# Kernel optimization log

Measured on AMD Instinct MI355X. Metric: run time of the kernel, lower is better.

## Reference

```python
"""Two consecutive layers of a conditioned hybrid decoder trunk with parallel head groups (Hymba-style).

Each layer: adaLN-modulated pre-RMSNorm -> ONE combined input projection whose columns are split among
four token-mixer head groups (short gated conv, stick-breaking attention, MoBA block-sparse attention with
QK-norm + rotary, Conformer convolution module) -> concatenation -> ONE output projection -> gated residual;
then adaLN-modulated pre-RMSNorm -> squared-ReLU MLP -> gated residual. All mixers are causal.

Inputs:
  x          (BATCH, SEQ, D_MODEL) float32   residual stream
  c          (BATCH, D_MODEL)      float32   per-sequence conditioning vector
  positions  (BATCH, SEQ)          int32     absolute positions (rotary)
  per-layer parameters stacked on a leading DEPTH axis
Output:
  (BATCH, SEQ, D_MODEL)
"""
import math
import jax, jax.numpy as jnp
from jax import lax

D_MODEL = 1024
BATCH = 8
SEQ = 8192
DEPTH = 2

N_MIXERS = 4
GROUP_WIDTH = D_MODEL // N_MIXERS
MIX_WIDTH = N_MIXERS * GROUP_WIDTH
HEAD_DIM = 64
N_HEADS = GROUP_WIDTH // HEAD_DIM
IN_WIDTH = 11 * GROUP_WIDTH
SHORT_CONV_WIDTH = 3
CONFORMER_CONV_WIDTH = 31
SB_Q_BLOCK = 128
MOBA_BLOCK = 256
MOBA_TOPK = 3
MOBA_Q_CHUNK = 64
ROPE_THETA = 10000.0
D_FF = 4 * D_MODEL
EPS = 1e-6


def rms_norm(x, g):
    xf = x.astype(jnp.float32)
    y = xf * lax.rsqrt(jnp.mean(xf * xf, axis=-1, keepdims=True) + EPS)
    return (y * g.astype(jnp.float32)).astype(x.dtype)


def layer_norm(x, g, b):
    xf = x.astype(jnp.float32)
    mu = jnp.mean(xf, axis=-1, keepdims=True)
    var = jnp.mean(jnp.square(xf - mu), axis=-1, keepdims=True)
    y = (xf - mu) * lax.rsqrt(var + EPS)
    return (y * g.astype(jnp.float32) + b.astype(jnp.float32)).astype(x.dtype)


def causal_depthwise_conv(x, w):
    k = w.shape[0]
    ch = x.shape[-1]
    return lax.conv_general_dilated(
        x, w.astype(x.dtype)[:, None, :], window_strides=(1,), padding=[(k - 1, 0)],
        dimension_numbers=('NWC', 'WIO', 'NWC'), feature_group_count=ch)


def to_heads(t):
    b, s, _ = t.shape
    return t.reshape(b, s, N_HEADS, HEAD_DIM).transpose(0, 2, 1, 3)


def from_heads(t):
    b, h, s, d = t.shape
    return t.transpose(0, 2, 1, 3).reshape(b, s, h * d)


def apply_rope(t, positions):
    half = HEAD_DIM // 2
    inv_freq = jnp.exp(-math.log(ROPE_THETA) * jnp.arange(half, dtype=jnp.float32) / half)
    ang = positions.astype(jnp.float32)[:, None, :, None] * inv_freq
    cos, sin = jnp.cos(ang), jnp.sin(ang)
    tf = t.astype(jnp.float32)
    t1, t2 = tf[..., :half], tf[..., half:]
    return jnp.concatenate([t1 * cos - t2 * sin, t2 * cos + t1 * sin], axis=-1).astype(t.dtype)


def stick_breaking_attention(q, k, v):
    b, h, s, d = q.shape
    nq = s // SB_Q_BLOCK
    scale = 1.0 / math.sqrt(d)
    q_blocks = q.reshape(b, h, nq, SB_Q_BLOCK, d).transpose(2, 0, 1, 3, 4)
    starts = jnp.arange(nq, dtype=jnp.int32) * SB_Q_BLOCK
    kf = k.astype(jnp.float32)
    vf = v.astype(jnp.float32)
    kpos = jnp.arange(s, dtype=jnp.int32)

    def block(args):
        qi, start = args
        z = jnp.einsum('bhqd,bhkd->bhqk', qi.astype(jnp.float32), kf) * scale
        qpos = start + jnp.arange(SB_Q_BLOCK, dtype=jnp.int32)
        mask = kpos[None, :] < qpos[:, None]
        log_1mb = jnp.where(mask, jax.nn.log_sigmoid(-z), 0.0)
        suffix = lax.cumsum(log_1mb, axis=3, reverse=True) - log_1mb
        a = jnp.where(mask, jnp.exp(jax.nn.log_sigmoid(z) + suffix), 0.0)
        return jnp.einsum('bhqk,bhkd->bhqd', a, vf)

    out = lax.map(block, (q_blocks, starts))
    return out.transpose(1, 2, 0, 3, 4).reshape(b, h, s, d).astype(q.dtype)


def moba_attention(q, k, v):
    b, h, s, d = q.shape
    nb = -(-s // MOBA_BLOCK)
    pad = nb * MOBA_BLOCK - s
    kp = jnp.pad(k, ((0, 0), (0, 0), (0, pad), (0, 0)))
    vp = jnp.pad(v, ((0, 0), (0, 0), (0, pad), (0, 0)))
    k_blocks = kp.reshape(b, h, nb, MOBA_BLOCK, d)
    v_blocks = vp.reshape(b, h, nb, MOBA_BLOCK, d)
    k_mean = jnp.mean(k_blocks.astype(jnp.float32), axis=3)
    topk = min(MOBA_TOPK, nb)
    scale = 1.0 / math.sqrt(d)
    nq = s // MOBA_Q_CHUNK
    q_chunks = q.reshape(b, h, nq, MOBA_Q_CHUNK, d).transpose(2, 0, 1, 3, 4)
    starts = jnp.arange(nq, dtype=jnp.int32) * MOBA_Q_CHUNK
    bidx = jnp.arange(b)[:, None, None, None]
    hidx = jnp.arange(h)[None, :, None, None]
    block_ids = jnp.arange(nb, dtype=jnp.int32)

    def chunk(args):
        qi, start = args
        qf = qi.astype(jnp.float32)
        own = start // MOBA_BLOCK
        gate = jnp.einsum('bhqd,bhnd->bhqn', qf, k_mean)
        gate = jnp.where(block_ids < own, gate, -jnp.inf)
        _, idx = lax.top_k(gate, topk)
        sel_valid = jnp.arange(topk, dtype=jnp.int32) < own
        kg = k_blocks[bidx, hidx, idx].astype(jnp.float32)
        vg = v_blocks[bidx, hidx, idx].astype(jnp.float32)
        s_sel = jnp.einsum('bhqd,bhqnkd->bhqnk', qf, kg) * scale
        s_sel = jnp.where(sel_valid[:, None], s_sel, -jnp.inf)
        s_sel = s_sel.reshape(b, h, MOBA_Q_CHUNK, topk * MOBA_BLOCK)
        k_own = lax.dynamic_slice_in_dim(kp, own * MOBA_BLOCK, MOBA_BLOCK, axis=2).astype(jnp.float32)
        v_own = lax.dynamic_slice_in_dim(vp, own * MOBA_BLOCK, MOBA_BLOCK, axis=2).astype(jnp.float32)
        s_own = jnp.einsum('bhqd,bhkd->bhqk', qf, k_own) * scale
        qpos = start + jnp.arange(MOBA_Q_CHUNK, dtype=jnp.int32)
        kpos = own * MOBA_BLOCK + jnp.arange(MOBA_BLOCK, dtype=jnp.int32)
        s_own = jnp.where(kpos[None, :] <= qpos[:, None], s_own, -jnp.inf)
        p = jax.nn.softmax(jnp.concatenate([s_sel, s_own], axis=-1), axis=-1)
        p_sel, p_own = p[..., :topk * MOBA_BLOCK], p[..., topk * MOBA_BLOCK:]
        vg = vg.reshape(b, h, MOBA_Q_CHUNK, topk * MOBA_BLOCK, d)
        return (jnp.einsum('bhqm,bhqmd->bhqd', p_sel, vg)
                + jnp.einsum('bhqk,bhkd->bhqd', p_own, v_own))

    out = lax.map(chunk, (q_chunks, starts))
    return out.transpose(1, 2, 0, 3, 4).reshape(b, h, s, d).astype(q.dtype)


def qk_norm(t, g):
    return rms_norm(t, g)


def hybrid_layer(x, c_act, positions, w_ada, b_ada, g_norm1, w_in, w_sconv, w_cconv, b_cconv,
                 g_cln, b_cln, g_q, g_k, w_out, g_norm2, w_mlp1, w_mlp2):
    G = GROUP_WIDTH
    mod = (c_act @ w_ada + b_ada)[:, None, :]
    shift1, scale1, gate1, shift2, scale2, gate2 = jnp.split(mod, 6, axis=-1)

    hcur = rms_norm(x, g_norm1) * (1.0 + scale1) + shift1
    proj = hcur @ w_in
    sc_b, sc_c, sc_h = proj[..., 0:G], proj[..., G:2 * G], proj[..., 2 * G:3 * G]
    sb_q, sb_k, sb_v = proj[..., 3 * G:4 * G], proj[..., 4 * G:5 * G], proj[..., 5 * G:6 * G]
    mb_q, mb_k, mb_v = proj[..., 6 * G:7 * G], proj[..., 7 * G:8 * G], proj[..., 8 * G:9 * G]
    cf_a, cf_g = proj[..., 9 * G:10 * G], proj[..., 10 * G:11 * G]

    y_a = sc_b * causal_depthwise_conv(sc_c * sc_h, w_sconv)
    y_b = from_heads(stick_breaking_attention(to_heads(sb_q), to_heads(sb_k), to_heads(sb_v)))
    q = apply_rope(qk_norm(to_heads(mb_q), g_q), positions)
    k = apply_rope(qk_norm(to_heads(mb_k), g_k), positions)
    y_c = from_heads(moba_attention(q, k, to_heads(mb_v)))
    u = cf_a * jax.nn.sigmoid(cf_g)
    u = causal_depthwise_conv(u, w_cconv) + b_cconv
    y_d = jax.nn.silu(layer_norm(u, g_cln, b_cln))

    mix = jnp.concatenate([y_a, y_b, y_c, y_d], axis=-1) @ w_out
    x = x + gate1 * mix

    h2 = rms_norm(x, g_norm2) * (1.0 + scale2) + shift2
    f = jnp.square(jax.nn.relu(h2 @ w_mlp1)) @ w_mlp2
    return x + gate2 * f


def setup_inputs(seed: int = 0) -> dict:
    key = jax.random.key(seed)
    ks = jax.random.split(key, 18)
    nrm = jax.random.normal
    f32 = jnp.float32
    G = GROUP_WIDTH
    x = nrm(ks[0], (BATCH, SEQ, D_MODEL), f32)
    c = nrm(ks[1], (BATCH, D_MODEL), f32)
    offsets = jax.random.randint(ks[2], (BATCH, 1), 0, 4096, dtype=jnp.int32)
    positions = (offsets + jnp.arange(SEQ, dtype=jnp.int32)[None, :]).astype(jnp.int32)
    w_ada = nrm(ks[3], (DEPTH, D_MODEL, 6 * D_MODEL), f32) * (0.5 * D_MODEL ** -0.5)
    b_ada = 0.02 * nrm(ks[4], (DEPTH, 6 * D_MODEL), f32)
    g_norm1 = 1.0 + 0.05 * nrm(ks[5], (DEPTH, D_MODEL), f32)
    w_in = nrm(ks[6], (DEPTH, D_MODEL, IN_WIDTH), f32) * D_MODEL ** -0.5
    w_sconv = nrm(ks[7], (DEPTH, SHORT_CONV_WIDTH, G), f32) * SHORT_CONV_WIDTH ** -0.5
    w_cconv = nrm(ks[8], (DEPTH, CONFORMER_CONV_WIDTH, G), f32) * CONFORMER_CONV_WIDTH ** -0.5
    b_cconv = 0.02 * nrm(ks[9], (DEPTH, G), f32)
    g_cln = 1.0 + 0.05 * nrm(ks[10], (DEPTH, G), f32)
    b_cln = 0.02 * nrm(ks[11], (DEPTH, G), f32)
    g_q = 1.0 + 0.05 * nrm(ks[12], (DEPTH, HEAD_DIM), f32)
    g_k = 1.0 + 0.05 * nrm(ks[13], (DEPTH, HEAD_DIM), f32)
    w_out = nrm(ks[14], (DEPTH, MIX_WIDTH, D_MODEL), f32) * MIX_WIDTH ** -0.5
    g_norm2 = 1.0 + 0.05 * nrm(ks[15], (DEPTH, D_MODEL), f32)
    w_mlp1 = nrm(ks[16], (DEPTH, D_MODEL, D_FF), f32) * D_MODEL ** -0.5
    w_mlp2 = nrm(ks[17], (DEPTH, D_FF, D_MODEL), f32) * D_FF ** -0.5
    return {'x': x, 'c': c, 'positions': positions, 'w_ada': w_ada, 'b_ada': b_ada,
            'g_norm1': g_norm1, 'w_in': w_in, 'w_sconv': w_sconv, 'w_cconv': w_cconv,
            'b_cconv': b_cconv, 'g_cln': g_cln, 'b_cln': b_cln, 'g_q': g_q, 'g_k': g_k,
            'w_out': w_out, 'g_norm2': g_norm2, 'w_mlp1': w_mlp1, 'w_mlp2': w_mlp2}


def reference(x, c, positions, w_ada, b_ada, g_norm1, w_in, w_sconv, w_cconv, b_cconv,
              g_cln, b_cln, g_q, g_k, w_out, g_norm2, w_mlp1, w_mlp2):
    c_act = jax.nn.silu(c)
    for l in range(DEPTH):
        x = hybrid_layer(x, c_act, positions, w_ada[l], b_ada[l], g_norm1[l], w_in[l],
                         w_sconv[l], w_cconv[l], b_cconv[l], g_cln[l], b_cln[l],
                         g_q[l], g_k[l], w_out[l], g_norm2[l], w_mlp1[l], w_mlp2[l])
    return x
```

## Files before the change

### kernel.hip

```cpp
#include <hip/hip_runtime.h>
#include <hip/hip_cooperative_groups.h>
#include <cstdio>
#include <cstdint>
namespace cg = cooperative_groups;
namespace pg8 {
#define PG8_LAS __attribute__((address_space(3)))
typedef unsigned short bf16_t;
typedef short bf16x8 __attribute__((ext_vector_type(8)));
typedef float f32x4 __attribute__((ext_vector_type(4)));
typedef unsigned u32x4 __attribute__((ext_vector_type(4)));
constexpr int BM = 256, BK = 64, HALF = 128, HTB = HALF * BK * 2  , STAGE_BYTES = 8 * HTB, NXCD = 8, WGM = 8;

__host__ __device__ __forceinline__ int lds_byte(int r, int c) { const int st = (r >> 4) * 2 + (c >> 5), rr = r & 15, cc = c & 31, ob = rr * 64 + cc * 2; return st * 1024 + (ob ^ (((ob >> 9) & 1) << 5)); }
__host__ __device__ __forceinline__ void stage_rc(int b, int& R, int& C) { const int st = b / 1024, sb = b % 1024, swz = sb ^ (((sb >> 9) & 1) << 5); R = (st >> 1) * 16 + swz / 64; C = (st & 1) * 32 + (swz % 64) / 2; }
__host__ __device__ __forceinline__ int perm32(int rho) { const int n = rho >> 4, i = rho & 15; return 8 * (i >> 2) + 4 * n + (i & 3); }

struct Unit { int pm, pn; };
struct Gemm { const bf16_t* A; const bf16_t* Bt; int M, N, K; };

struct StaticOrder {
    int nM, nN, nwg, G, c;
    __host__ __device__ void init(int M, int N, int G_, int c_) { nM = M / BM; nN = N / BM; nwg = nM * nN; G = G_; c = c_; }
    __host__ __device__ bool next(int i, Unit& u) const {
        const long L = (long)i * G + c; if (L >= nwg) return false;
        int wgid = (int)L; { const int q = nwg / NXCD, r = nwg % NXCD, xcd = wgid % NXCD, off = wgid / NXCD; wgid = (xcd < r ? xcd * (q + 1) : r * (q + 1) + (xcd - r) * q) + off; }
        const int nig = WGM * nN, gid = wgid / nig, fm = gid * WGM, gsz = (nM - fm) < WGM ? (nM - fm) : WGM;
        u.pm = fm + ((wgid % nig) % gsz); u.pn = (wgid % nig) / gsz; return true;
    }
    __device__ __forceinline__ void a_ready(const Unit&) const {}
    __device__ __forceinline__ void done(const Unit&) const {}
};
__device__ __forceinline__ unsigned cvt_pk_bf16(float lo, float hi) { unsigned r; asm volatile("v_cvt_pk_bf16_f32 %0, %1, %2" : "=v"(r) : "v"(lo), "v"(hi)); return r; }
typedef float f32x2 __attribute__((ext_vector_type(2)));
__device__ __forceinline__ unsigned short bf16_1(float v) { return (unsigned short)(cvt_pk_bf16(v, v) & 0xffffu); }
struct EpiProj {
    static constexpr bool PERM = true, AFTER_DRAIN = false;
    bf16_t* O; int ldc; bf16_t* vt_sb; bf16_t* vt_mb; const float* rowss; const float* bias2;
    __device__ __forceinline__ void operator()(const f32x4 (&acc)[2][2][4][2], const Unit& u, int wr, int wc, int fr, int fq) const {
        const float* bb = bias2 + (size_t)(u.pm >> 5) * ldc + u.pn * BM + wc * 32 + 8 * fq;
        f32x4 bv[2][2]; float rs[2][4];
#pragma unroll
        for (int bj = 0; bj < 2; ++bj)
#pragma unroll
            for (int n = 0; n < 2; ++n) bv[bj][n] = *(const f32x4*)(bb + bj * HALF + 4 * n);
#pragma unroll
        for (int ai = 0; ai < 2; ++ai)
#pragma unroll
            for (int m = 0; m < 4; ++m) rs[ai][m] = rsqrtf(rowss[u.pm * BM + ai * HALF + wr * 64 + m * 16 + fr] * (1.f / 1024.f) + 1e-6f);
        if (u.pn == 5 || u.pn == 8) {
            bf16_t* vt = (u.pn == 5) ? vt_sb : vt_mb;
            const int b = u.pm >> 5, s0 = (u.pm & 31) * 256 + wr * 64 + fr;
#pragma unroll
            for (int bj = 0; bj < 2; ++bj)
#pragma unroll
                for (int n = 0; n < 2; ++n)
#pragma unroll
                    for (int e = 0; e < 4; ++e) {
                        const int c = 128 * bj + 32 * wc + 8 * fq + 4 * n + e;
                        bf16_t* col = vt + ((size_t)((b * 4 + (c >> 6)) * 64 + (c & 63))) * 8192 + s0;
#pragma unroll
                        for (int ai = 0; ai < 2; ++ai)
#pragma unroll
                            for (int m = 0; m < 4; ++m) col[ai * 128 + m * 16] = bf16_1(acc[ai][bj][m][n][e] * rs[ai][m] + bv[bj][n][e]);
                    }
        } else {
            const int row0 = u.pm * BM + wr * 64 + fr, col0 = u.pn * BM + wc * 32 + 8 * fq;
#pragma unroll
            for (int ai = 0; ai < 2; ++ai)
#pragma unroll
                for (int m = 0; m < 4; ++m) { bf16_t* rowp = O + (size_t)(row0 + ai * HALF + m * 16) * ldc + col0;
#pragma unroll
                    for (int bj = 0; bj < 2; ++bj) { const f32x4 v0 = acc[ai][bj][m][0] * rs[ai][m] + bv[bj][0], v1 = acc[ai][bj][m][1] * rs[ai][m] + bv[bj][1];
                        u32x4 w; w.x = cvt_pk_bf16(v0[0], v0[1]); w.y = cvt_pk_bf16(v0[2], v0[3]); w.z = cvt_pk_bf16(v1[0], v1[1]); w.w = cvt_pk_bf16(v1[2], v1[3]);
                        *(u32x4*)(rowp + bj * HALF) = w; } }
        }
    }
};
struct EpiRelu2 {
    static constexpr bool PERM = true, AFTER_DRAIN = false;
    bf16_t* O; int ldc; const float* rowss; const float* bias2;
    __device__ __forceinline__ void operator()(const f32x4 (&acc)[2][2][4][2], const Unit& u, int wr, int wc, int fr, int fq) const {
        const int row0 = u.pm * BM + wr * 64 + fr, col0 = u.pn * BM + wc * 32 + 8 * fq;
        const float* bb = bias2 + (size_t)(u.pm >> 5) * ldc + col0;
        f32x4 bv[2][2];
#pragma unroll
        for (int bj = 0; bj < 2; ++bj)
#pragma unroll
            for (int n = 0; n < 2; ++n) bv[bj][n] = *(const f32x4*)(bb + bj * HALF + 4 * n);
#pragma unroll
        for (int ai = 0; ai < 2; ++ai)
#pragma unroll
            for (int m = 0; m < 4; ++m) { bf16_t* rowp = O + (size_t)(row0 + ai * HALF + m * 16) * ldc + col0; const float rs = rsqrtf(rowss[row0 + ai * HALF + m * 16] * (1.f / 1024.f) + 1e-6f);
#pragma unroll
                for (int bj = 0; bj < 2; ++bj) { f32x4 v0 = acc[ai][bj][m][0] * rs + bv[bj][0], v1 = acc[ai][bj][m][1] * rs + bv[bj][1];
#pragma unroll
                    for (int e = 0; e < 4; ++e) { const float a0 = fmaxf(v0[e], 0.f), a1 = fmaxf(v1[e], 0.f); v0[e] = a0 * a0; v1[e] = a1 * a1; }
                    u32x4 w; w.x = cvt_pk_bf16(v0[0], v0[1]); w.y = cvt_pk_bf16(v0[2], v0[3]); w.z = cvt_pk_bf16(v1[0], v1[1]); w.w = cvt_pk_bf16(v1[2], v1[3]);
                    *(u32x4*)(rowp + bj * HALF) = w; } }
    }
};
struct EpiRes {
    static constexpr bool PERM = true, AFTER_DRAIN = false;
    const float* base; float* out; const float* gate; bf16_t* xn; float* rowss; const float* gnext; const float* scnext;
    __device__ __forceinline__ void operator()(const f32x4 (&acc)[2][2][4][2], const Unit& u, int wr, int wc, int fr, int fq) const {
        const float* g = gate + (size_t)(u.pm >> 5) * 6144;
        const int col0 = u.pn * BM + wc * 32 + 8 * fq;
        f32x4 gv[2][2], gs[2][2];
#pragma unroll
        for (int bj = 0; bj < 2; ++bj)
#pragma unroll
            for (int n = 0; n < 2; ++n) { gv[bj][n] = *(const f32x4*)(g + col0 + bj * HALF + n * 4);
                if (xn) gs[bj][n] = *(const f32x4*)(gnext + col0 + bj * HALF + n * 4) * (1.f + *(const f32x4*)(scnext + (size_t)(u.pm >> 5) * 6144 + col0 + bj * HALF + n * 4));
                else gs[bj][n] = (f32x4){0.f, 0.f, 0.f, 0.f}; }
#pragma unroll
        for (int ai = 0; ai < 2; ++ai)
#pragma unroll
            for (int m = 0; m < 4; ++m) { const int row = u.pm * BM + ai * HALF + wr * 64 + m * 16 + fr; const size_t off = (size_t)row * 1024 + col0; float ss = 0.f;
#pragma unroll
                for (int bj = 0; bj < 2; ++bj) {
                    const f32x4 b0 = *(const f32x4*)(base + off + bj * HALF), b1 = *(const f32x4*)(base + off + bj * HALF + 4);
                    const f32x4 o0 = b0 + gv[bj][0] * acc[ai][bj][m][0], o1 = b1 + gv[bj][1] * acc[ai][bj][m][1];
                    *(f32x4*)(out + off + bj * HALF) = o0; *(f32x4*)(out + off + bj * HALF + 4) = o1;
                    if (xn) { const f32x4 y0 = o0 * gs[bj][0], y1 = o1 * gs[bj][1];
                        u32x4 w; w.x = cvt_pk_bf16(y0[0], y0[1]); w.y = cvt_pk_bf16(y0[2], y0[3]); w.z = cvt_pk_bf16(y1[0], y1[1]); w.w = cvt_pk_bf16(y1[2], y1[3]);
                        *(u32x4*)(xn + off + bj * HALF) = w;
                        ss += ((o0[0] * o0[0] + o0[1] * o0[1]) + (o0[2] * o0[2] + o0[3] * o0[3])) + ((o1[0] * o1[0] + o1[1] * o1[1]) + (o1[2] * o1[2] + o1[3] * o1[3])); } }
                if (xn) { ss += __shfl_xor(ss, 16); ss += __shfl_xor(ss, 32); if (fq == 0) atomicAdd(rowss + row, ss); } }
    }
};
template <class Epi, class Sched, bool ALIGN_EPI = false, bool SP2 = false>
__device__ __forceinline__ void gemm_phase(PG8_LAS unsigned char* lds, const Gemm g, const Sched& S, const Epi& E, int tid_in) {
    int tid_l = tid_in; asm volatile("" : "+v"(tid_l));
    const int tid = tid_l, wid = __builtin_amdgcn_readfirstlane(tid >> 6), lane = tid & 63, wr = wid >> 2, wc = wid & 3, fr = lane & 15, fq = lane >> 4;
    const int K = g.K, nt = K / BK;
    unsigned voffA[2], voffB[2];
#pragma unroll
    for (int i = 0; i < 2; ++i) { int R, C; stage_rc(tid * 16 + i * 8192, R, C); const int Rb = Epi::PERM ? ((R & ~31) + perm32(R & 31)) : R;
        voffA[i] = (unsigned)(R * K + C) * 2u; voffB[i] = (unsigned)(Rb * K + C) * 2u; }
    const size_t kstep = (size_t)(BK * 2);
    const size_t hstep = (size_t)HALF * K * 2;
    const size_t tstep = 2 * hstep;
    const unsigned ldsw = (unsigned)wid * 1024u;
    const int aoff = lds_byte(wr * 64 + fr, fq * 8), boff = lds_byte(wc * 32 + fr, fq * 8);
#define PG8_SA(b, h) (((b) * 2 + (h)) * HTB)
#define PG8_SB(b, h) ((4 + (b) * 2 + (h)) * HTB)
#define PG8_STAGE(bufoff, gbase, voff) do { _Pragma("unroll") for (int _i = 0; _i < 2; ++_i) \
        __builtin_amdgcn_global_load_lds((const unsigned*)((const char*)(gbase) + (voff)[_i]), (PG8_LAS unsigned*)(lds + (bufoff) + ldsw + _i * 8192), 16, 0, 0); } while (0)
#define PG8_LDA(dst, b, h) do { _Pragma("unroll") for (int m = 0; m < 4; ++m) _Pragma("unroll") for (int k = 0; k < 2; ++k) dst[m][k] = *(const PG8_LAS bf16x8*)(lds + PG8_SA(b, h) + aoff + m * 2048 + k * 1024); } while (0)
#define PG8_LDB(dst, b, h) do { _Pragma("unroll") for (int n = 0; n < 2; ++n) _Pragma("unroll") for (int k = 0; k < 2; ++k) dst[n][k] = *(const PG8_LAS bf16x8*)(lds + PG8_SB(b, h) + boff + n * 2048 + k * 1024); } while (0)
#define PG8_MMA(ai, bj, At, Bt) do { __builtin_amdgcn_s_setprio(1); _Pragma("unroll") for (int m = 0; m < 4; ++m) _Pragma("unroll") for (int n = 0; n < 2; ++n) _Pragma("unroll") for (int k = 0; k < 2; ++k) \
        acc[ai][bj][m][n] = __builtin_amdgcn_mfma_f32_16x16x32_bf16(Bt[n][k], At[m][k], acc[ai][bj][m][n], 0, 0, 0); __builtin_amdgcn_s_setprio(0); } while (0)
#define PG8_WAIT_V(n) asm volatile("s_waitcnt vmcnt(" #n ")" ::: "memory")
#define PG8_WAIT_L(n) asm volatile("s_waitcnt lgkmcnt(" #n ")" ::: "memory")
#define PG8_BAR __builtin_amdgcn_s_barrier()
#define PG8_SCHED __builtin_amdgcn_sched_barrier(0)
    Unit cur, nxt; int ui = 0;
    if (!S.next(0, cur)) return;
    f32x4 acc[2][2][4][2];
#pragma unroll
    for (int a = 0; a < 2; ++a)
#pragma unroll
        for (int b = 0; b < 2; ++b)
#pragma unroll
            for (int m = 0; m < 4; ++m)
#pragma unroll
                for (int n = 0; n < 2; ++n) acc[a][b][m][n] = (f32x4){0.f, 0.f, 0.f, 0.f};
    bf16x8 At[4][2], B0[2][2], B1[2][2];
    const char* cA = (const char*)g.A + (size_t)cur.pm * tstep; const char* cB = (const char*)g.Bt + (size_t)cur.pn * tstep;
    S.a_ready(cur);
    if constexpr (SP2) {
        PG8_STAGE(PG8_SB(0, 0), cB, voffB); PG8_STAGE(PG8_SB(0, 1), cB + hstep, voffB); PG8_STAGE(PG8_SA(0, 0), cA, voffA); PG8_STAGE(PG8_SA(0, 1), cA + hstep, voffA);
        if (wr == 1) PG8_BAR;
        PG8_WAIT_V(2); PG8_BAR;
        PG8_STAGE(PG8_SB(1, 0), cB + kstep, voffB); PG8_STAGE(PG8_SA(1, 0), cA + kstep, voffA); PG8_STAGE(PG8_SB(1, 1), cB + hstep + kstep, voffB);
        PG8_WAIT_V(6); PG8_BAR;
    } else {
        PG8_STAGE(PG8_SB(0, 0), cB, voffB); PG8_STAGE(PG8_SA(0, 0), cA, voffA); PG8_STAGE(PG8_SB(0, 1), cB + hstep, voffB); PG8_STAGE(PG8_SA(0, 1), cA + hstep, voffA);
        if (wr == 1) PG8_BAR;
        PG8_WAIT_V(4); PG8_BAR;
        PG8_STAGE(PG8_SB(1, 0), cB + kstep, voffB); PG8_STAGE(PG8_SA(1, 0), cA + kstep, voffA); PG8_STAGE(PG8_SB(1, 1), cB + hstep + kstep, voffB);
        PG8_WAIT_V(6); PG8_BAR;
    }
    for (;;) {
        const bool has_next = S.next(ui + 1, nxt);
        const char* nA = has_next ? (const char*)g.A + (size_t)nxt.pm * tstep : cA; const char* nB = has_next ? (const char*)g.Bt + (size_t)nxt.pn * tstep : cB;
        for (int t = 0; t < nt; t += 2) {
            const bool last = (t == nt - 2);
            const char* a1 = cA + (size_t)(t + 1) * kstep;
            const char* a2 = last ? nA : cA + (size_t)(t + 2) * kstep; const char* b2 = last ? nB : cB + (size_t)(t + 2) * kstep;
            const char* a3 = a2 + kstep; const char* b3 = b2 + kstep;
            if (last && has_next) S.a_ready(nxt);
            if constexpr (SP2) {
            PG8_LDB(B0, 0, 0); PG8_LDB(B1, 0, 1); PG8_SCHED; PG8_LDA(At, 0, 0); PG8_STAGE(PG8_SA(1, 1), a1 + hstep, voffA);
            PG8_WAIT_V(8); PG8_WAIT_L(0); PG8_BAR; PG8_MMA(0, 0, At, B0); PG8_MMA(0, 1, At, B1); PG8_BAR; PG8_SCHED;
            PG8_LDA(At, 0, 1); PG8_STAGE(PG8_SB(0, 0), b2, voffB); PG8_STAGE(PG8_SB(0, 1), b2 + hstep, voffB); PG8_STAGE(PG8_SA(0, 0), a2, voffA);
            PG8_WAIT_V(8); PG8_WAIT_L(0); PG8_BAR; PG8_MMA(1, 0, At, B0); PG8_MMA(1, 1, At, B1); PG8_BAR; PG8_SCHED;
            PG8_LDB(B0, 1, 0); PG8_LDB(B1, 1, 1); PG8_SCHED; PG8_LDA(At, 1, 0); PG8_STAGE(PG8_SA(0, 1), a2 + hstep, voffA);
            PG8_WAIT_V(8); PG8_WAIT_L(0); PG8_BAR; PG8_MMA(0, 0, At, B0); PG8_MMA(0, 1, At, B1); PG8_BAR; PG8_SCHED;
            PG8_LDA(At, 1, 1); PG8_STAGE(PG8_SB(1, 0), b3, voffB); PG8_STAGE(PG8_SB(1, 1), b3 + hstep, voffB); PG8_STAGE(PG8_SA(1, 0), a3, voffA);
            PG8_WAIT_V(8); PG8_WAIT_L(0); PG8_BAR; PG8_MMA(1, 0, At, B0); PG8_MMA(1, 1, At, B1); PG8_BAR; PG8_SCHED;
            } else {
            PG8_LDB(B0, 0, 0); PG8_SCHED; PG8_LDA(At, 0, 0); PG8_STAGE(PG8_SA(1, 1), a1 + hstep, voffA);
            PG8_WAIT_L(8); PG8_BAR; PG8_WAIT_L(0); PG8_MMA(0, 0, At, B0); PG8_BAR; PG8_SCHED;
            PG8_LDB(B1, 0, 1); PG8_STAGE(PG8_SB(0, 0), b2, voffB);
            PG8_BAR; PG8_WAIT_L(0); PG8_MMA(0, 1, At, B1); PG8_BAR;
            PG8_LDA(At, 0, 1); PG8_STAGE(PG8_SA(0, 0), a2, voffA);
            PG8_BAR; PG8_WAIT_L(0); PG8_MMA(1, 0, At, B0); PG8_BAR; PG8_SCHED;
            PG8_STAGE(PG8_SB(0, 1), b2 + hstep, voffB);
            PG8_WAIT_V(6); PG8_BAR; PG8_MMA(1, 1, At, B1); PG8_BAR;
            PG8_LDB(B0, 1, 0); PG8_SCHED; PG8_LDA(At, 1, 0); PG8_STAGE(PG8_SA(0, 1), a2 + hstep, voffA);
            PG8_WAIT_L(8); PG8_BAR; PG8_WAIT_L(0); PG8_MMA(0, 0, At, B0); PG8_BAR; PG8_SCHED;
            PG8_LDB(B1, 1, 1); PG8_STAGE(PG8_SB(1, 0), b3, voffB);
            PG8_BAR; PG8_WAIT_L(0); PG8_MMA(0, 1, At, B1); PG8_BAR;
            PG8_LDA(At, 1, 1); PG8_STAGE(PG8_SA(1, 0), a3, voffA);
            PG8_BAR; PG8_WAIT_L(0); PG8_MMA(1, 0, At, B0); PG8_BAR; PG8_SCHED;
            PG8_STAGE(PG8_SB(1, 1), b3 + hstep, voffB);
            PG8_WAIT_V(6); PG8_BAR; PG8_MMA(1, 1, At, B1); PG8_BAR;
            }
        }
        if constexpr (ALIGN_EPI) { if (wr == 0) PG8_BAR; }
        if constexpr (!Epi::AFTER_DRAIN) { E(acc, cur, wr, wc, fr, fq); S.done(cur); }
        if (!has_next) break;
#pragma unroll
        for (int a = 0; a < 2; ++a)
#pragma unroll
            for (int b = 0; b < 2; ++b)
#pragma unroll
                for (int m = 0; m < 4; ++m)
#pragma unroll
                    for (int n = 0; n < 2; ++n) acc[a][b][m][n] = (f32x4){0.f, 0.f, 0.f, 0.f};
        cur = nxt; cA = nA; cB = nB; ++ui;
        if constexpr (ALIGN_EPI) { if (wr == 1) PG8_BAR; }
    }
    PG8_WAIT_V(0);
    if constexpr (!ALIGN_EPI) { if (wr == 0) PG8_BAR; }
    PG8_BAR;
    if constexpr (Epi::AFTER_DRAIN) { E.fused(acc, cur, wr, wc, fr, fq, lds, wid, lane); S.done(cur); }
#undef PG8_SA
#undef PG8_SB
#undef PG8_STAGE
#undef PG8_LDA
#undef PG8_LDB
#undef PG8_MMA
#undef PG8_WAIT_V
#undef PG8_WAIT_L
#undef PG8_BAR
#undef PG8_SCHED
}
}

constexpr int NB = 8, SEQ = 8192, DM = 1024, MTOK = NB * SEQ, INW = 2816, FF = 4096, NWAVES = 8;
constexpr size_t MiB = 1u << 20;
constexpr size_t WS_CTL = 1 * MiB, CTL_ZERO_BYTES = 16384;
constexpr size_t WS_MOD = 0, WS_KMEAN = 512 * 1024;
constexpr size_t WS_WIN = 2 * MiB, WS_WOUT = 14 * MiB, WS_W1 = 18 * MiB, WS_W2 = 34 * MiB;
constexpr size_t WS_VTSB = 50 * MiB, WS_VTMB = 82 * MiB;
constexpr size_t WS_XN = 128 * MiB, WS_Y = 256 * MiB, WS_PROJ = 384 * MiB;
constexpr size_t WS_POUT = WS_XN;
constexpr size_t WS_PML = 896 * MiB, WS_QM = 904 * MiB, WS_SQ = 906 * MiB, WS_ROWSS = 908 * MiB, WS_BIAS2 = 909 * MiB, WS_END = 910 * MiB;
constexpr int LDS_BYTES = 135168;
constexpr int N_PHASES = 18;
constexpr int BIAS2_L = 8 * INW + 8 * FF;

typedef unsigned short bf16;
typedef short bf16x8 __attribute__((ext_vector_type(8)));
typedef float f32x4 __attribute__((ext_vector_type(4)));
typedef float f32x2 __attribute__((ext_vector_type(2)));
typedef float f32x16 __attribute__((ext_vector_type(16)));
typedef unsigned u32x4 __attribute__((ext_vector_type(4)));
typedef unsigned u32x2 __attribute__((ext_vector_type(2)));
typedef __bf16 bf16x2_t __attribute__((ext_vector_type(2)));
#define LAS __attribute__((address_space(3)))
__device__ __forceinline__ unsigned pk2(float lo, float hi) { f32x2 v = {lo, hi}; bf16x2_t b = __builtin_convertvector(v, bf16x2_t); return __builtin_bit_cast(unsigned, b); }
__device__ __forceinline__ float bflo(unsigned w) { return __uint_as_float(w << 16); }
__device__ __forceinline__ float bfhi(unsigned w) { return __uint_as_float(w & 0xffff0000u); }
__device__ __forceinline__ void unpack8(const u32x4 w, float (&f)[8]) {
    f[0] = bflo(w.x); f[1] = bfhi(w.x); f[2] = bflo(w.y); f[3] = bfhi(w.y); f[4] = bflo(w.z); f[5] = bfhi(w.z); f[6] = bflo(w.w); f[7] = bfhi(w.w); }
__device__ __forceinline__ u32x4 pack8(const float (&f)[8]) { u32x4 w; w.x = pk2(f[0], f[1]); w.y = pk2(f[2], f[3]); w.z = pk2(f[4], f[5]); w.w = pk2(f[6], f[7]); return w; }
__device__ __forceinline__ float wave_sum(float v) {
#pragma unroll
    for (int o = 1; o < 64; o <<= 1) v += __shfl_xor(v, o);
    return v;
}
__device__ __forceinline__ float ex2(float x) { return __builtin_amdgcn_exp2f(x); }
__device__ __forceinline__ float lg2(float x) { return __builtin_amdgcn_logf(x); }

struct Args { const float* in[18]; float* out; unsigned char* ws; int ph_lo, ph_hi; };

__device__ __forceinline__ void p0_transpose_item(const float* W, int K, int N, bf16* WT, LAS float* scr, int item, int lane) {
    const int nblk = N / 32, kb = item / nblk, nb = item % nblk, k0 = 64 * kb, n0 = 32 * nb;
#pragma unroll 8
    for (int i = 0; i < 32; ++i) { const int kk = 2 * i + (lane >> 5); scr[kk * 33 + (lane & 31)] = W[(size_t)(k0 + kk) * N + n0 + (lane & 31)]; }
    asm volatile("s_waitcnt lgkmcnt(0)" ::: "memory");
    const int c = lane & 7;
#pragma unroll
    for (int j = 0; j < 4; ++j) { const int n = (lane >> 3) + 8 * j; const LAS float* s = scr + (8 * c) * 33 + n;
        u32x4 o; o.x = pk2(s[0 * 33], s[1 * 33]); o.y = pk2(s[2 * 33], s[3 * 33]); o.z = pk2(s[4 * 33], s[5 * 33]); o.w = pk2(s[6 * 33], s[7 * 33]);
        *(u32x4*)(WT + (size_t)(n0 + n) * K + k0 + 8 * c) = o; }
    asm volatile("s_waitcnt lgkmcnt(0)" ::: "memory");
}

__device__ __forceinline__ void p0_prologue(const Args& a, unsigned char* lds, int tid, int lane, int wave, int bx, int G) {
    {
        float* cact = (float*)lds;
        float* red = (float*)(lds + 32768);
        const float* c = a.in[1]; const float* w_ada = a.in[3]; const float* b_ada = a.in[4];
        float* mod = (float*)(a.ws + WS_MOD);
        if (bx < 192) { for (int i = tid; i < 8192; i += 512) { const float v = c[i]; cact[i] = v / (1.f + __expf(-v)); } }
        __syncthreads();
        for (int it = bx; it < 192; it += G) {
            const int l = it / 96, cgp = it % 96;
            const float* W = w_ada + (size_t)l * 1024 * 6144 + cgp * 64 + lane;
            float acc[8];
#pragma unroll
            for (int b = 0; b < 8; ++b) acc[b] = 0.f;
            for (int k = wave * 128; k < wave * 128 + 128; k += 4) {
                const float w0 = W[(size_t)k * 6144], w1 = W[(size_t)(k + 1) * 6144], w2 = W[(size_t)(k + 2) * 6144], w3 = W[(size_t)(k + 3) * 6144];
#pragma unroll
                for (int b = 0; b < 8; ++b) { const f32x4 cv = *(const f32x4*)(cact + b * 1024 + k); acc[b] += cv.x * w0 + cv.y * w1 + cv.z * w2 + cv.w * w3; }
            }
#pragma unroll
            for (int b = 0; b < 8; ++b) red[(wave * 8 + b) * 64 + lane] = acc[b];
            __syncthreads();
            { const int b = tid >> 6, j = tid & 63; float s = 0.f;
#pragma unroll
              for (int w = 0; w < 8; ++w) s += red[(w * 8 + b) * 64 + j];
              mod[(size_t)(l * 8 + b) * 6144 + cgp * 64 + j] = s + b_ada[l * 6144 + cgp * 64 + j]; }
            __syncthreads();
        }
        __syncthreads();
    }
    {
        LAS float* scr = (LAS float*)((LAS unsigned char*)lds + wave * 16384);
        const int gw = bx * NWAVES + wave, NGW = G * NWAVES;
        constexpr int I_IN = (DM / 64) * (INW / 32), I_OUT = (DM / 64) * (DM / 32), I_1 = (DM / 64) * (FF / 32), I_2 = (FF / 64) * (DM / 32);
        constexpr int PER_L = I_IN + I_OUT + I_1 + I_2;
        for (int it = gw; it < 2 * PER_L; it += NGW) {
            const int l = it / PER_L; int r = it % PER_L;
            if (r < I_IN) { p0_transpose_item(a.in[6] + (size_t)l * DM * INW, DM, INW, (bf16*)(a.ws + WS_WIN) + (size_t)l * INW * DM, scr, r, lane); continue; } r -= I_IN;
            if (r < I_OUT) { p0_transpose_item(a.in[14] + (size_t)l * DM * DM, DM, DM, (bf16*)(a.ws + WS_WOUT) + (size_t)l * DM * DM, scr, r, lane); continue; } r -= I_OUT;
            if (r < I_1) { p0_transpose_item(a.in[16] + (size_t)l * DM * FF, DM, FF, (bf16*)(a.ws + WS_W1) + (size_t)l * FF * DM, scr, r, lane); continue; } r -= I_1;
            p0_transpose_item(a.in[17] + (size_t)l * FF * DM, FF, DM, (bf16*)(a.ws + WS_W2) + (size_t)l * DM * FF, scr, r, lane);
        }
    }
}

__device__ __forceinline__ void norm_phase0(const float* x, bf16* xn, float* rowss, const float* g, const float* mod_l, int shift_chunk, int gw, int NGW, int lane) {
    for (int r0 = gw * 32; r0 < MTOK; r0 += NGW * 32) {
        const float* mb = mod_l + (size_t)(r0 >> 13) * 6144 + shift_chunk * 1024;
        f32x4 gs[4];
#pragma unroll
        for (int j = 0; j < 4; ++j) { const int c = 4 * lane + 256 * j; const f32x4 g4 = *(const f32x4*)(g + c), sc = *(const f32x4*)(mb + 1024 + c); gs[j] = g4 * (1.f + sc); }
#pragma unroll 2
        for (int i = 0; i < 32; ++i) {
            const float* xr = x + (size_t)(r0 + i) * DM + 4 * lane;
            f32x4 v[4]; float ss = 0.f;
#pragma unroll
            for (int j = 0; j < 4; ++j) { v[j] = *(const f32x4*)(xr + 256 * j); ss += (v[j].x * v[j].x + v[j].y * v[j].y) + (v[j].z * v[j].z + v[j].w * v[j].w); }
            const float tot = wave_sum(ss); if (lane == 0) rowss[r0 + i] = tot;
            bf16* orow = xn + (size_t)(r0 + i) * DM + 4 * lane;
#pragma unroll
            for (int j = 0; j < 4; ++j) { const f32x4 o = v[j] * gs[j]; u32x2 w; w.x = pk2(o.x, o.y); w.y = pk2(o.z, o.w); *(u32x2*)(orow + 256 * j) = w; }
        }
    }
}

__device__ __forceinline__ void bias2_item(const bf16* WT, const float* shift  , float* outp  , int N, int n, int lane) {
    const bf16* wr = WT + (size_t)n * DM + 8 * lane;
    float w[16]; { float t[8]; unpack8(*(const u32x4*)wr, t);
#pragma unroll
        for (int e = 0; e < 8; ++e) w[e] = t[e];
        unpack8(*(const u32x4*)(wr + 512), t);
#pragma unroll
        for (int e = 0; e < 8; ++e) w[8 + e] = t[e]; }
#pragma unroll
    for (int b = 0; b < 8; ++b) { const float* sp = shift + (size_t)b * 6144 + 8 * lane;
        const f32x4 s0 = *(const f32x4*)sp, s1 = *(const f32x4*)(sp + 4), s2 = *(const f32x4*)(sp + 512), s3 = *(const f32x4*)(sp + 516);
        float acc = (s0.x * w[0] + s0.y * w[1]) + (s0.z * w[2] + s0.w * w[3]) + (s1.x * w[4] + s1.y * w[5]) + (s1.z * w[6] + s1.w * w[7])
                  + (s2.x * w[8] + s2.y * w[9]) + (s2.z * w[10] + s2.w * w[11]) + (s3.x * w[12] + s3.y * w[13]) + (s3.z * w[14] + s3.w * w[15]);
        acc = wave_sum(acc);
        if (lane == 0) outp[(size_t)b * N + n] = acc; }
}

__device__ __forceinline__ void sc_item(const bf16* proj, bf16* Y, const float* wsc, int item, int tid) {
    const int cgp = tid & 31, ts = tid >> 5;
    float w[3][8];
#pragma unroll
    for (int k = 0; k < 3; ++k)
#pragma unroll
        for (int e = 0; e < 8; ++e) w[k][e] = wsc[k * 256 + cgp * 8 + e];
    const int r0 = item * 64;
#pragma unroll
    for (int p = 0; p < 4; ++p) {
        const int row = r0 + p * 16 + ts, t = row & (SEQ - 1);
        const bf16* pr = proj + (size_t)row * INW + cgp * 8;
        const u32x4 Bv = *(const u32x4*)pr;
        float acc[8];
#pragma unroll
        for (int e = 0; e < 8; ++e) acc[e] = 0.f;
#pragma unroll
        for (int k = 0; k < 3; ++k) { const int dt = 2 - k;
            if (t - dt >= 0) { const bf16* q = pr - (size_t)dt * INW; const u32x4 Cv = *(const u32x4*)(q + 256), Hv = *(const u32x4*)(q + 512); float c[8], h[8]; unpack8(Cv, c); unpack8(Hv, h);
#pragma unroll
                for (int e = 0; e < 8; ++e) acc[e] += w[k][e] * (c[e] * h[e]); } }
        float bb[8]; unpack8(Bv, bb);
#pragma unroll
        for (int e = 0; e < 8; ++e) bb[e] *= acc[e];
        *(u32x4*)(Y + (size_t)row * DM + cgp * 8) = pack8(bb);
    }
}

__device__ __forceinline__ void cf_item(const bf16* proj, bf16* Y, const float* wcc, const float* bcc, const float* gcl, const float* bcl, unsigned char* lds, int item, int tid, int lane, int wave) {
    float* U = (float*)lds;
    float* CO = (float*)(lds + 62 * 256 * 4);
    const int r0 = item * 32, t0 = r0 & (SEQ - 1);
    for (int idx = tid; idx < 62 * 32; idx += 512) {
        const int rr = idx >> 5, cgp = idx & 31, t = t0 - 30 + rr;
        float u[8];
#pragma unroll
        for (int e = 0; e < 8; ++e) u[e] = 0.f;
        if (t >= 0) { const bf16* p = proj + (size_t)(r0 - 30 + rr) * INW + 2304 + cgp * 8; const u32x4 av = *(const u32x4*)p, gv = *(const u32x4*)(p + 256); float aa[8], gg[8]; unpack8(av, aa); unpack8(gv, gg);
#pragma unroll
            for (int e = 0; e < 8; ++e) u[e] = aa[e] / (1.f + __expf(-gg[e])); }
        *(f32x4*)(U + rr * 256 + cgp * 8) = (f32x4){u[0], u[1], u[2], u[3]}; *(f32x4*)(U + rr * 256 + cgp * 8 + 4) = (f32x4){u[4], u[5], u[6], u[7]};
    }
    __syncthreads();
    {
        const int ch = tid & 255, half = tid >> 8;
        float w[31];
#pragma unroll
        for (int k = 0; k < 31; ++k) w[k] = wcc[k * 256 + ch];
        float uu[46];
#pragma unroll
        for (int i = 0; i < 46; ++i) uu[i] = U[(half * 16 + i) * 256 + ch];
        const float bias = bcc[ch];
#pragma unroll
        for (int tt = 0; tt < 16; ++tt) { float acc = bias;
#pragma unroll
            for (int k = 0; k < 31; ++k) acc += w[k] * uu[tt + k];
            CO[(half * 16 + tt) * 256 + ch] = acc; }
    }
    __syncthreads();
    {
        const f32x4 g4 = *(const f32x4*)(gcl + lane * 4), b4 = *(const f32x4*)(bcl + lane * 4);
#pragma unroll
        for (int i = 0; i < 4; ++i) { const int tl = wave * 4 + i;
            const f32x4 v = *(const f32x4*)(CO + tl * 256 + lane * 4);
            const float mean = wave_sum((v.x + v.y) + (v.z + v.w)) * (1.f / 256.f);
            const f32x4 d = v - mean;
            const float var = wave_sum((d.x * d.x + d.y * d.y) + (d.z * d.z + d.w * d.w)) * (1.f / 256.f);
            const float rstd = rsqrtf(var + 1e-6f);
            f32x4 y = d * rstd * g4 + b4;
            y.x = y.x / (1.f + __expf(-y.x)); y.y = y.y / (1.f + __expf(-y.y)); y.z = y.z / (1.f + __expf(-y.z)); y.w = y.w / (1.f + __expf(-y.w));
            u32x2 w2; w2.x = pk2(y.x, y.y); w2.y = pk2(y.z, y.w);
            *(u32x2*)(Y + (size_t)(r0 + tl) * DM + 768 + lane * 4) = w2; }
    }
    __syncthreads();
}

constexpr float C2 = 0.125f * 1.4426950408889634f;
__device__ __forceinline__ void prep_item(bf16* proj, const int* positions, const float* gq, const float* gk, float* kmean, unsigned char* lds, int item, int tid) {
    f32x2* cs = (f32x2*)lds;
    float* kacc = (float*)(lds + 4096);
    const int b = item >> 5, n = item & 31;
    const int g = tid >> 3, j = tid & 7, tk = g >> 2, h = g & 3;
    if (tid < 256) kacc[tid] = 0.f;
    float gqv[8], gkv[8], ksum[8];
#pragma unroll
    for (int e = 0; e < 8; ++e) { gqv[e] = gq[8 * j + e]; gkv[e] = gk[8 * j + e]; ksum[e] = 0.f; }
    const int f_t = tid & 31, tk_t = tid >> 5;
    const float inv_freq = expf((-9.210340371976184f * (float)f_t) / 32.0f);
    for (int p = 0; p < 16; ++p) {
        const int rowb = b * SEQ + n * 256 + p * 16;
        { const int pos = positions[rowb + tk_t]; const float ang = (float)pos * inv_freq;
          double rev = (double)ang * 0.15915494309189535; rev -= floor(rev); const float rf = (float)rev;
          cs[tk_t * 32 + f_t] = (f32x2){__builtin_amdgcn_cosf(rf), __builtin_amdgcn_sinf(rf)}; }
        __syncthreads();
#pragma unroll
        for (int which = 0; which < 2; ++which) {
            bf16* ptr = proj + (size_t)(rowb + tk) * INW + (which ? 1792 : 1536) + h * 64 + j * 8;
            float v[8]; unpack8(*(const u32x4*)ptr, v);
            float ss = 0.f;
#pragma unroll
            for (int e = 0; e < 8; ++e) ss += v[e] * v[e];
            ss += __shfl_xor(ss, 1); ss += __shfl_xor(ss, 2); ss += __shfl_xor(ss, 4);
            const float rstd = rsqrtf(ss * (1.f / 64.f) + 1e-6f);
            float o[8];
#pragma unroll
            for (int e = 0; e < 8; ++e) { const float y = v[e] * rstd * (which ? gkv[e] : gqv[e]); const float pt = __shfl_xor(y, 4); const f32x2 c = cs[tk * 32 + ((8 * j + e) & 31)];
                o[e] = (j < 4) ? (y * c.x - pt * c.y) : (y * c.x + pt * c.y); }
            if (which == 0) {
#pragma unroll
                for (int e = 0; e < 8; ++e) o[e] *= C2;
            } else {
#pragma unroll
                for (int e = 0; e < 8; ++e) ksum[e] += o[e];
            }
            *(u32x4*)ptr = pack8(o);
        }
        __syncthreads();
    }
#pragma unroll
    for (int e = 0; e < 8; ++e) atomicAdd(&kacc[h * 64 + 8 * j + e], ksum[e]);
    __syncthreads();
    if (tid < 256) kmean[((size_t)(b * 4 + (tid >> 6)) * 32 + n) * 64 + (tid & 63)] = kacc[tid] * (1.f / 256.f);
    __syncthreads();
}

#define MFMA32(a, b, c) __builtin_amdgcn_mfma_f32_32x32x16_bf16((a), (b), (c), 0, 0, 0)
__device__ __forceinline__ int kperm(int rho) { return (rho & 19) | ((rho & 4) << 1) | ((rho & 8) >> 1); }
__device__ __forceinline__ constexpr int kidx(int r, int hi) { return (r & 7) + 8 * hi + 16 * (r >> 3); }
__device__ __forceinline__ constexpr int crow(int r, int hi) { return (r & 3) + 8 * (r >> 2) + 4 * hi; }
constexpr float NEG = -1e30f;

__device__ __forceinline__ void load_k(bf16x8 (&kf)[4], const bf16* Kb, int key0, int lane) {
    const bf16* p = Kb + (size_t)(key0 + kperm(lane & 31)) * INW + (lane >> 5) * 8;
#pragma unroll
    for (int kk = 0; kk < 4; ++kk) kf[kk] = *(const bf16x8*)(p + 16 * kk);
}
__device__ __forceinline__ void load_v(bf16x8 (&vf)[4], const bf16* VTb, int key0, int lane) {
    const bf16* p = VTb + (size_t)(lane & 31) * SEQ + key0 + 8 * (lane >> 5);
    vf[0] = *(const bf16x8*)p; vf[1] = *(const bf16x8*)(p + 16); vf[2] = *(const bf16x8*)(p + 32 * SEQ); vf[3] = *(const bf16x8*)(p + 32 * SEQ + 16);
}
__device__ __forceinline__ void load_q(bf16x8 (&qf)[4], const bf16* Qrow0, int lane) {
    const bf16* p = Qrow0 + (size_t)(lane & 31) * INW + 8 * (lane >> 5);
#pragma unroll
    for (int kk = 0; kk < 4; ++kk) qf[kk] = *(const bf16x8*)(p + 16 * kk);
}
__device__ __forceinline__ void pv_acc(f32x16 (&o)[2], const bf16x8 (&vf)[4], const float (&a)[16]) {
    u32x4 w0, w1;
    w0.x = pk2(a[0], a[1]); w0.y = pk2(a[2], a[3]); w0.z = pk2(a[4], a[5]); w0.w = pk2(a[6], a[7]);
    w1.x = pk2(a[8], a[9]); w1.y = pk2(a[10], a[11]); w1.z = pk2(a[12], a[13]); w1.w = pk2(a[14], a[15]);
    const bf16x8 p0 = __builtin_bit_cast(bf16x8, w0), p1 = __builtin_bit_cast(bf16x8, w1);
    o[0] = MFMA32(vf[0], p0, o[0]); o[0] = MFMA32(vf[1], p1, o[0]);
    o[1] = MFMA32(vf[2], p0, o[1]); o[1] = MFMA32(vf[3], p1, o[1]);
}
__device__ __forceinline__ void store_o_p(bf16* p, const f32x16 (&o)[2], float sc) {
#pragma unroll
    for (int dh = 0; dh < 2; ++dh)
#pragma unroll
        for (int g4 = 0; g4 < 4; ++g4) { u32x2 w; w.x = pk2(o[dh][4 * g4] * sc, o[dh][4 * g4 + 1] * sc); w.y = pk2(o[dh][4 * g4 + 2] * sc, o[dh][4 * g4 + 3] * sc); *(u32x2*)(p + dh * 32 + 8 * g4) = w; }
}
__device__ __forceinline__ void store_o(bf16* Yb, const f32x16 (&o)[2], float sc, int lane) { store_o_p(Yb + (size_t)(lane & 31) * DM + 4 * (lane >> 5), o, sc); }

constexpr float SBSC = 0.125f * 1.4426950408889634f, SBTH = -160.f;
template <bool DIAG> __device__ __forceinline__ void sb_qt(const bf16x8 (&kf)[4], const bf16x8 (&vf)[4], const bf16x8 (&qf)[4], f32x16 (&o)[2], float& carry, int ql, int hi) {
    f32x16 s = {};
#pragma unroll
    for (int kk = 0; kk < 4; ++kk) s = MFMA32(kf[kk], qf[kk], s);
    float L[16], zl[16];
    float lo = 0.f, up = 0.f;
#pragma unroll
    for (int r = 0; r < 16; ++r) { const float z = s[r] * SBSC; const float e = ex2(-fabsf(z)); const float sp = fmaxf(z, 0.f) + lg2(1.f + e);
        const bool valid = !DIAG || (kidx(r, hi) < ql);
        L[r] = valid ? -sp : 0.f; zl[r] = valid ? (z - sp) : -INFINITY;
        if (r < 8) lo += L[r]; else up += L[r]; }
    const float plo = __shfl_xor(lo, 32), pup = __shfl_xor(up, 32);
    const float offU = hi ? carry : carry + pup;
    const float offL = hi ? (carry + up + pup) : (carry + pup + up + plo);
    carry += (lo + plo) + (up + pup);
    float a[16];
    float run = offU;
#pragma unroll
    for (int r = 15; r >= 8; --r) { a[r] = ex2(zl[r] + run); run += L[r]; }
    run = offL;
#pragma unroll
    for (int r = 7; r >= 0; --r) { a[r] = ex2(zl[r] + run); run += L[r]; }
    pv_acc(o, vf, a);
}
__device__ __forceinline__ void sb_item(const bf16* proj, const bf16* vt, bf16* Y, int bh, int qt, int lane) {
    const int b = bh >> 2, h = bh & 3, hi = lane >> 5, ql = lane & 31, q0r = qt * 32;
    const bf16* Qb = proj + (size_t)b * SEQ * INW + 768 + h * 64;
    const bf16* Kb = proj + (size_t)b * SEQ * INW + 1024 + h * 64;
    const bf16* VTb = vt + (size_t)bh * 64 * SEQ;
    bf16x8 q[4]; load_q(q, Qb + (size_t)q0r * INW, lane);
    f32x16 o[2] = {}; float c = 0.f;
    bf16x8 kf[4], vf[4];
    load_k(kf, Kb, q0r, lane); load_v(vf, VTb, q0r, lane);
    sb_qt<true>(kf, vf, q, o, c, ql, hi);
    for (int key0 = q0r - 32; key0 >= 0; key0 -= 32) {
        if (__all(c < SBTH)) break;
        load_k(kf, Kb, key0, lane); load_v(vf, VTb, key0, lane);
        sb_qt<false>(kf, vf, q, o, c, ql, hi);
    }
    store_o(Y + (size_t)(b * SEQ + q0r) * DM + 256 + h * 64, o, 1.f, lane);
}

template <int MODE  > __device__ __forceinline__ void mb_qt(const bf16x8 (&kf)[4], const bf16x8 (&vf)[4], const bf16x8 (&qf)[4], f32x16 (&o)[2], float& mref, float& lsum, bool sel, int ql, int hi) {
    f32x16 s = {};
#pragma unroll
    for (int kk = 0; kk < 4; ++kk) s = MFMA32(kf[kk], qf[kk], s);
    if (MODE == 2) {
#pragma unroll
        for (int r = 0; r < 16; ++r) if (kidx(r, hi) > ql) s[r] = NEG;
    }
    float tm = s[0];
#pragma unroll
    for (int r = 1; r < 16; ++r) tm = fmaxf(tm, s[r]);
    tm = fmaxf(tm, __shfl_xor(tm, 32));
    tm = sel ? tm : NEG;
    if (__any(tm > mref + 16.f)) { const float mn = fmaxf(mref, tm), al = ex2(mref - mn); lsum *= al; o[0] *= al; o[1] *= al; mref = mn; }
    const float me = sel ? mref : INFINITY;
    float p[16];
#pragma unroll
    for (int r = 0; r < 16; ++r) { p[r] = ex2(s[r] - me); lsum += p[r]; }
    pv_acc(o, vf, p);
}
__device__ __forceinline__ unsigned topk_mask(const float* km, const bf16x8 (&qf)[4], int own, int lane) {
    const int hi = lane >> 5;
    f32x16 g = {};
#pragma unroll
    for (int kk = 0; kk < 4; ++kk) { const float* kp = km + (lane & 31) * 64 + 16 * kk + 8 * hi; const f32x4 x0 = *(const f32x4*)kp, x1 = *(const f32x4*)(kp + 4);
        u32x4 wh; wh.x = pk2(x0.x, x0.y); wh.y = pk2(x0.z, x0.w); wh.z = pk2(x1.x, x1.y); wh.w = pk2(x1.z, x1.w);
        u32x4 wl; wl.x = pk2(x0.x - bflo(wh.x), x0.y - bfhi(wh.x)); wl.y = pk2(x0.z - bflo(wh.y), x0.w - bfhi(wh.y)); wl.z = pk2(x1.x - bflo(wh.z), x1.y - bfhi(wh.z)); wl.w = pk2(x1.z - bflo(wh.w), x1.w - bfhi(wh.w));
        g = MFMA32(__builtin_bit_cast(bf16x8, wh), qf[kk], g); g = MFMA32(__builtin_bit_cast(bf16x8, wl), qf[kk], g); }
    float gv[16];
#pragma unroll
    for (int r = 0; r < 16; ++r) gv[r] = (crow(r, hi) < own) ? g[r] : NEG;
    unsigned mask = 0u;
#pragma unroll
    for (int round = 0; round < 3; ++round) {
        float bm = gv[0]; int bi = crow(0, hi);
#pragma unroll
        for (int r = 1; r < 16; ++r) if (gv[r] > bm) { bm = gv[r]; bi = crow(r, hi); }
        const float pm = __shfl_xor(bm, 32); const int pi = __shfl_xor(bi, 32);
        const bool takep = (pm > bm) || (pm == bm && pi < bi);
        const float cm = takep ? pm : bm; const int ci = takep ? pi : bi;
        if (cm > -1e29f) mask |= 1u << ci;
#pragma unroll
        for (int r = 0; r < 16; ++r) if (crow(r, hi) == ci) gv[r] = NEG;
    }
    return mask;
}
__device__ __forceinline__ void moba_select(const bf16* proj, const float* kmean, unsigned* QM, unsigned long long* SQ, int bh, int chunk, int lane) {
    const int b = bh >> 2, h = bh & 3, qstart = chunk * 64, own = chunk >> 2;
    const bf16* Qb = proj + (size_t)b * SEQ * INW + 1536 + h * 64;
    unsigned m0 = 0u, m1 = 0u;
    if (own > 0) { bf16x8 q0[4], q1[4]; load_q(q0, Qb + (size_t)qstart * INW, lane); load_q(q1, Qb + (size_t)(qstart + 32) * INW, lane);
        m0 = topk_mask(kmean + (size_t)bh * 32 * 64, q0, own, lane); m1 = topk_mask(kmean + (size_t)bh * 32 * 64, q1, own, lane); }
    if (lane < 32) { QM[(size_t)bh * SEQ + qstart + lane] = m0; QM[(size_t)bh * SEQ + qstart + 32 + lane] = m1; }
    unsigned long long mine = 0ull;
#pragma unroll
    for (int n = 0; n < 32; ++n) { const unsigned long long b0 = __ballot((m0 >> n) & 1u) & 0xffffffffull, b1 = __ballot((m1 >> n) & 1u) & 0xffffffffull; const unsigned long long v = b0 | (b1 << 32); if (lane == n) mine = v; }
    if (lane < 32) SQ[((size_t)bh * 128 + chunk) * 32 + lane] = mine;
}
__device__ __forceinline__ int select_nth(unsigned long long m, int r) {
    int pos = 0; unsigned w = (unsigned)m; int c = __popc(w);
    if (r >= c) { r -= c; w = (unsigned)(m >> 32); pos = 32; }
    c = __popc(w & 0xffffu); if (r >= c) { r -= c; w >>= 16; pos += 16; }
    c = __popc(w & 0xffu); if (r >= c) { r -= c; w >>= 8; pos += 8; }
    c = __popc(w & 0xfu); if (r >= c) { r -= c; w >>= 4; pos += 4; }
    c = __popc(w & 3u); if (r >= c) { r -= c; w >>= 2; pos += 2; }
    if (r >= (int)(w & 1u)) pos += 1;
    return pos;
}
__device__ __forceinline__ void moba_past(const bf16* proj, const bf16* vt, const unsigned* QM, const unsigned long long* SQ, bf16* POUT, f32x2* PML, int bh, int w, int lane) {
    const int b = bh >> 2, h = bh & 3, hi = lane >> 5, ql = lane & 31;
    const bf16* Qb = proj + (size_t)b * SEQ * INW + 1536 + h * 64;
    const bf16* Kb = proj + (size_t)b * SEQ * INW + 1792 + h * 64;
    const bf16* VTb = vt + (size_t)bh * 64 * SEQ;
    const unsigned long long* sq = SQ + (size_t)bh * 128 * 32;
    int gbase = 0;
    for (int n = 0; n < 31; ++n) {
        const int c0 = 2 * lane;
        const unsigned long long m0 = (c0 >= 4 * (n + 1)) ? sq[c0 * 32 + n] : 0ull;
        const unsigned long long m1 = (c0 + 1 >= 4 * (n + 1)) ? sq[(c0 + 1) * 32 + n] : 0ull;
        const int cA = __popcll(m0), tot = cA + __popcll(m1);
        int incl = tot;
#pragma unroll
        for (int o = 1; o < 64; o <<= 1) { const int t = __shfl_up(incl, o); if (lane >= o) incl += t; }
        const int ex = incl - tot, T = __builtin_amdgcn_readlane(incl, 63);
        const int ntile = (T + 31) >> 5;
        for (int k = (w - gbase) & 63; k < ntile; k += 64) {
            bf16x8 kf[4], vf[4], kg[4], vg[4];
            load_k(kf, Kb, n * 256, lane); load_v(vf, VTb, n * 256, lane);
            const int p = 32 * k + ql;
            unsigned long long cand = __ballot(tot > 0 && ex < 32 * k + 32 && ex + tot > 32 * k);
            int qidx = (n + 1) * 256;
            while (cand) {
                const int j = __ffsll((long long)cand) - 1; cand &= cand - 1ull;
                const int exj = __builtin_amdgcn_readlane(ex, j), totj = __builtin_amdgcn_readlane(tot, j), cAj = __builtin_amdgcn_readlane(cA, j);
                const unsigned m0lo = __builtin_amdgcn_readlane((unsigned)m0, j), m0hi = __builtin_amdgcn_readlane((unsigned)(m0 >> 32), j);
                const unsigned m1lo = __builtin_amdgcn_readlane((unsigned)m1, j), m1hi = __builtin_amdgcn_readlane((unsigned)(m1 >> 32), j);
                if (p >= exj && p < exj + totj) { int r = p - exj; unsigned long long mm = ((unsigned long long)m0hi << 32) | m0lo; int ch = 2 * j;
                    if (r >= cAj) { r -= cAj; mm = ((unsigned long long)m1hi << 32) | m1lo; ch += 1; }
                    qidx = ch * 64 + select_nth(mm, r); }
            }
            const bool valid = p < T;
            bf16x8 q[4];
            { const bf16* qp = Qb + (size_t)qidx * INW + 8 * hi;
#pragma unroll
              for (int kk = 0; kk < 4; ++kk) q[kk] = *(const bf16x8*)(qp + 16 * kk); }
            f32x16 o[2] = {}; float mref = NEG, lsum = 0.f;
            for (int t = 0; t < 8; t += 2) {
                load_k(kg, Kb, n * 256 + 32 * (t + 1), lane); load_v(vg, VTb, n * 256 + 32 * (t + 1), lane);
                mb_qt<1>(kf, vf, q, o, mref, lsum, true, ql, hi);
                if (t + 2 < 8) { load_k(kf, Kb, n * 256 + 32 * (t + 2), lane); load_v(vf, VTb, n * 256 + 32 * (t + 2), lane); }
                mb_qt<1>(kg, vg, q, o, mref, lsum, true, ql, hi);
            }
            lsum += __shfl_xor(lsum, 32);
            if (valid) { const unsigned qm = QM[(size_t)bh * SEQ + qidx]; const int slot = __popc(qm & ((1u << n) - 1u));
                const size_t pi = ((size_t)bh * SEQ + qidx) * 3 + slot;
                store_o_p(POUT + pi * 64 + 4 * hi, o, 1.f / lsum);
                if (hi == 0) PML[pi] = (f32x2){mref, lsum}; }
        }
        gbase += ntile;
    }
}
__device__ __forceinline__ void moba_own(const bf16* proj, const bf16* vt, const bf16* POUT, const f32x2* PML, bf16* Y, int bh, int qt, int lane) {
    const int b = bh >> 2, h = bh & 3, hi = lane >> 5, ql = lane & 31, q0r = qt * 32, own = qt >> 3;
    const bf16* Qb = proj + (size_t)b * SEQ * INW + 1536 + h * 64;
    const bf16* Kb = proj + (size_t)b * SEQ * INW + 1792 + h * 64;
    const bf16* VTb = vt + (size_t)bh * 64 * SEQ;
    bf16x8 q[4]; load_q(q, Qb + (size_t)q0r * INW, lane);
    f32x16 o[2] = {}; float mref = NEG, lsum = 0.f;
    bf16x8 kf[4], vf[4];
    load_k(kf, Kb, q0r, lane); load_v(vf, VTb, q0r, lane);
    mb_qt<2>(kf, vf, q, o, mref, lsum, true, ql, hi);
    for (int key0 = own * 256; key0 < q0r; key0 += 32) { load_k(kf, Kb, key0, lane); load_v(vf, VTb, key0, lane); mb_qt<1>(kf, vf, q, o, mref, lsum, true, ql, hi); }
    lsum += __shfl_xor(lsum, 32);
    const int ns = own < 3 ? own : 3;
    const size_t pi = ((size_t)bh * SEQ + q0r + ql) * 3;
    f32x2 ml[3]; float M = mref;
#pragma unroll
    for (int s = 0; s < 3; ++s) { ml[s] = (f32x2){NEG, 0.f}; if (s < ns) { ml[s] = PML[pi + s]; M = fmaxf(M, ml[s].x); } }
    const float wown = ex2(mref - M); float den = lsum * wown;
    o[0] *= wown; o[1] *= wown;
#pragma unroll
    for (int s = 0; s < 3; ++s) if (s < ns) { const float wsl = ml[s].y * ex2(ml[s].x - M); den += wsl; const bf16* ps = POUT + (pi + s) * 64 + 4 * hi;
#pragma unroll
        for (int dh = 0; dh < 2; ++dh)
#pragma unroll
            for (int g4 = 0; g4 < 4; ++g4) { const u32x2 v = *(const u32x2*)(ps + dh * 32 + 8 * g4);
                o[dh][4 * g4] += wsl * bflo(v.x); o[dh][4 * g4 + 1] += wsl * bfhi(v.x); o[dh][4 * g4 + 2] += wsl * bflo(v.y); o[dh][4 * g4 + 3] += wsl * bfhi(v.y); } }
    store_o(Y + (size_t)(b * SEQ + q0r) * DM + 512 + h * 64, o, 1.f / den, lane);
}

#define XB_TMO      128
#define XB_XCNT(j)  (256  + 64 * (j))
#define XB_XSUB(j)  (1280 + 64 * (j))
#define XB_XGEN(j)  (2304 + 64 * (j))
#define XB_TOP      3328
#define XB_TOPGEN   3392
#define XCD_BAR_WORDS 3456
#define XB_SPIN_CAP (1u << 18)

__device__ __forceinline__ unsigned xb_ld(unsigned* p)              { return __hip_atomic_load(p, __ATOMIC_RELAXED, __HIP_MEMORY_SCOPE_AGENT); }
__device__ __forceinline__ unsigned xb_add(unsigned* p, unsigned v) { return __hip_atomic_fetch_add(p, v, __ATOMIC_RELAXED, __HIP_MEMORY_SCOPE_AGENT); }
__device__ __forceinline__ unsigned xb_xcc_id() { return (unsigned)__builtin_amdgcn_s_getreg((3 << 11) | 20) & 0xFu; }
#define XB_SPIN(cond, bar) do { unsigned _sp = 0; while (cond) { __builtin_amdgcn_s_sleep(1); \
    if ((++_sp & 255u) == 0u) { if (xb_ld(&(bar)[XB_TMO])) break; if (_sp > XB_SPIN_CAP) { atomicAdd(&(bar)[XB_TMO], 1u); break; } } } } while (0)

struct XcdBarrier {
    unsigned* bar; unsigned x;
    volatile LAS unsigned* st;
};

__device__ __forceinline__ XcdBarrier xcd_barrier_post(unsigned* bar, volatile LAS unsigned* st, bool t0) {
    XcdBarrier b; b.bar = bar; b.x = xb_xcc_id(); b.st = st;
    if (t0) (void)xb_add(&bar[XB_XCNT(b.x)], 1u);
    return b;
}
__device__ __forceinline__ void xcd_barrier_complete(unsigned* bar, unsigned x, unsigned& nloc, unsigned& nx) {
    const unsigned G = gridDim.x * gridDim.y * gridDim.z;
    unsigned sum, cnt, mine, sp = 0u;
    for (;;) {
        sum = 0u; cnt = 0u; mine = 0u;
#pragma unroll
        for (unsigned j = 0; j < 16; ++j) { const unsigned c = xb_ld(&bar[XB_XCNT(j)]); sum += c; cnt += (c > 0u) ? 1u : 0u; mine = (j == x) ? c : mine; }
        if (sum == G) break;
        __builtin_amdgcn_s_sleep(1);
        if ((++sp & 255u) == 0u) { if (xb_ld(&bar[XB_TMO])) break; if (sp > XB_SPIN_CAP) { atomicAdd(&bar[XB_TMO], 1u); break; } }
    }
    nloc = mine > 0u ? mine : 1u; nx = cnt > 0u ? cnt : 1u;
}

__device__ __forceinline__ void xcd_barrier(const XcdBarrier& b, bool t0) {
    asm volatile("s_waitcnt vmcnt(0)" ::: "memory");
    __syncthreads();
    if (t0) {
        unsigned* bar = b.bar;
        __builtin_amdgcn_s_waitcnt(0);
        unsigned nloc = b.st[0], nx = b.st[1];
        if (nloc == 0u) { xcd_barrier_complete(bar, b.x, nloc, nx); b.st[0] = nloc; b.st[1] = nx; }
        const unsigned old = xb_add(&bar[XB_XSUB(b.x)], 1u);
        const unsigned gen = old / nloc;
        if (old + 1u == (gen + 1u) * nloc) {
            __builtin_amdgcn_fence(__ATOMIC_RELEASE, "agent");
            asm volatile("s_waitcnt vmcnt(0)" ::: "memory");
            const unsigned og = xb_add(&bar[XB_TOP], 1u);
            const unsigned tg = og / nx;
            if (og + 1u == (tg + 1u) * nx) xb_add(&bar[XB_TOPGEN], 1u);
            else XB_SPIN(xb_ld(&bar[XB_TOPGEN]) == tg, bar);
            __builtin_amdgcn_fence(__ATOMIC_ACQUIRE, "agent");
            xb_add(&bar[XB_XGEN(b.x)], 1u);
            asm volatile("s_waitcnt vmcnt(0)" ::: "memory");
        } else {
            XB_SPIN(xb_ld(&bar[XB_XGEN(b.x)]) == gen, bar);
            __builtin_amdgcn_fence(__ATOMIC_ACQUIRE, "agent");
            asm volatile("s_waitcnt vmcnt(0)" ::: "memory");
        }
    }
    __syncthreads();
}
#ifndef MK_PER_PHASE
#define MK_PER_PHASE 0
#endif
__global__ void __launch_bounds__(NWAVES * 64, 2) hybrid_fwd(Args a) {
    extern __shared__ __attribute__((aligned(16))) unsigned char lds[];
    cg::grid_group grid = cg::this_grid();
    const int G0 = gridDim.x, bx0 = blockIdx.x;
    volatile LAS unsigned* MISC = (volatile LAS unsigned*)((LAS unsigned char*)lds + 131072);
    if (threadIdx.x < 32) MISC[threadIdx.x] = 0u;
    __syncthreads();
    const int wave0 = __builtin_amdgcn_readfirstlane((int)threadIdx.x >> 6);
#define PHASE_IDS int lane = (int)__builtin_amdgcn_mbcnt_hi(~0u, __builtin_amdgcn_mbcnt_lo(~0u, 0u)); asm volatile("" : "+v"(lane)); int bx = bx0, G = G0; asm volatile("" : "+s"(bx), "+s"(G));   \
    const int wave = wave0; const int tid = wave * 64 + lane; const int gw = bx * NWAVES + wave, NGW = G * NWAVES; const int vcu = (G % 8 == 0) ? (bx % 8) * (G / 8) + bx / 8 : bx; (void)tid; (void)gw; (void)NGW; (void)vcu;
    XcdBarrier bar = xcd_barrier_post((unsigned*)(a.ws + WS_CTL), MISC + 8, threadIdx.x == 0);
    unsigned char* ws = a.ws;
    float* mod = (float*)(ws + WS_MOD);
    float* kmean = (float*)(ws + WS_KMEAN);
    bf16* XN = (bf16*)(ws + WS_XN); bf16* Yb = (bf16*)(ws + WS_Y); bf16* PROJ = (bf16*)(ws + WS_PROJ); bf16* HB = (bf16*)(ws + WS_PROJ);
    bf16* VTSB = (bf16*)(ws + WS_VTSB); bf16* VTMB = (bf16*)(ws + WS_VTMB);
    float* ROWSS = (float*)(ws + WS_ROWSS); float* BIAS2 = (float*)(ws + WS_BIAS2);
    bf16* POUT = (bf16*)(ws + WS_POUT); f32x2* PML = (f32x2*)(ws + WS_PML); unsigned* QM = (unsigned*)(ws + WS_QM); unsigned long long* SQ = (unsigned long long*)(ws + WS_SQ);
    const int lo = a.ph_lo, hi_ = a.ph_hi; (void)lo; (void)hi_;
#if MK_PER_PHASE
#define IN(k) (lo <= (k) && (k) < hi_)
#define SEAM(k) do { if (IN(k) && IN((k) + 1)) grid.sync(); } while (0)
#else
#define IN(k) true
#define SEAM(k) do { unsigned ln_ = __builtin_amdgcn_mbcnt_hi(~0u, __builtin_amdgcn_mbcnt_lo(~0u, 0u)); asm volatile("" : "+v"(ln_)); const bool t0_ = (wave0 == 0) && (ln_ == 0u); xcd_barrier(bar, t0_); } while (0)
#endif

#ifndef NO_P0
    if (IN(0)) { PHASE_IDS for (int i = bx * 512 + tid; i < 3 * MTOK; i += G * 512) ROWSS[MTOK + i] = 0.f;
        p0_prologue(a, lds, tid, lane, wave, bx, G); }
#endif
    grid.sync();
    for (int l = 0; l < 2; ++l) {
        const int pb = 1 + 9 * l - (l ? 1 : 0);
        const float* mod_l = mod + (size_t)l * 8 * 6144;
        const float* xin = (l == 0) ? a.in[0] : a.out;
        float* bias_in = BIAS2 + (size_t)l * BIAS2_L; float* bias_m1 = bias_in + 8 * INW;
        if (l == 0) {
            if (IN(pb + 0)) { PHASE_IDS
                for (int it = gw; it < 2 * (INW + FF); it += NGW) { const int ll = it / (INW + FF), r = it % (INW + FF); const float* md = mod + (size_t)ll * 8 * 6144; float* bi = BIAS2 + (size_t)ll * BIAS2_L;
                    if (r < INW) bias2_item((const bf16*)(ws + WS_WIN) + (size_t)ll * INW * DM, md, bi, INW, r, lane);
                    else bias2_item((const bf16*)(ws + WS_W1) + (size_t)ll * FF * DM, md + 3 * 1024, bi + 8 * INW, FF, r - INW, lane); }
                norm_phase0(xin, XN, ROWSS, a.in[5], mod_l, 0, gw, NGW, lane); }
            SEAM(pb + 0);
        }
        if (IN(pb + 1)) { PHASE_IDS
            pg8::Gemm g{XN, (const bf16*)(ws + WS_WIN) + (size_t)l * INW * DM, MTOK, INW, DM}; pg8::StaticOrder S; S.init(MTOK, INW, G, bx);
            pg8::EpiProj E{PROJ, INW, VTSB, VTMB, ROWSS + (size_t)(2 * l) * MTOK, bias_in};
            pg8::gemm_phase<pg8::EpiProj, pg8::StaticOrder, true, true>((PG8_LAS unsigned char*)lds, g, S, E, tid);
        }
        SEAM(pb + 1);
        if (IN(pb + 2)) { PHASE_IDS
#ifndef NO_PREP
            for (int it = bx; it < 256; it += G) prep_item(PROJ, (const int*)a.in[2], a.in[12] + l * 64, a.in[13] + l * 64, kmean, lds, it, tid);
#endif
#ifndef NO_CF
            for (int it = bx; it < MTOK / 32; it += G) cf_item(PROJ, Yb, a.in[8] + l * 31 * 256, a.in[9] + l * 256, a.in[10] + l * 256, a.in[11] + l * 256, lds, it, tid, lane, wave);
#endif
#ifndef NO_SC
            for (int it = bx; it < MTOK / 64; it += G) sc_item(PROJ, Yb, a.in[7] + l * 3 * 256, it, tid);
#endif
#ifndef NO_SB
            for (int it = vcu * NWAVES + wave; it < 32 * 256; it += NGW) sb_item(PROJ, VTSB, Yb, it >> 8, it & 255, lane);
#endif
        }
        SEAM(pb + 2);
        if (IN(pb + 3)) { PHASE_IDS
#ifndef NO_MOBA
            for (int it = vcu * NWAVES + wave; it < 32 * 128; it += NGW) moba_select(PROJ, kmean, QM, SQ, it >> 7, it & 127, lane);
#endif
        }
        SEAM(pb + 3);
        if (IN(pb + 4)) { PHASE_IDS
#ifndef NO_MOBA
            for (int wi = vcu * NWAVES + wave; wi < 32 * 64; wi += NGW) moba_past(PROJ, VTMB, QM, SQ, POUT, PML, wi >> 6, wi & 63, lane);
#endif
        }
        SEAM(pb + 4);
        if (IN(pb + 5)) { PHASE_IDS
#ifndef NO_MOBA
            for (int it = vcu * NWAVES + wave; it < 32 * 256; it += NGW) moba_own(PROJ, VTMB, POUT, PML, Yb, it >> 8, it & 255, lane);
#endif
        }
        SEAM(pb + 5);
        if (IN(pb + 6)) { PHASE_IDS
            pg8::Gemm g{Yb, (const bf16*)(ws + WS_WOUT) + (size_t)l * DM * DM, MTOK, DM, DM}; pg8::StaticOrder S; S.init(MTOK, DM, G, bx);
            pg8::EpiRes E{xin, a.out, mod_l + 2 * 1024, XN, ROWSS + (size_t)(2 * l + 1) * MTOK, a.in[15] + l * DM, mod_l + 4 * 1024};
            pg8::gemm_phase<pg8::EpiRes, pg8::StaticOrder, true, true>((PG8_LAS unsigned char*)lds, g, S, E, tid);
        }
        SEAM(pb + 6);
        if (IN(pb + 7)) { PHASE_IDS
            pg8::Gemm g{XN, (const bf16*)(ws + WS_W1) + (size_t)l * FF * DM, MTOK, FF, DM}; pg8::StaticOrder S; S.init(MTOK, FF, G, bx);
            pg8::EpiRelu2 E{HB, FF, ROWSS + (size_t)(2 * l + 1) * MTOK, bias_m1};
            pg8::gemm_phase<pg8::EpiRelu2, pg8::StaticOrder, true, true>((PG8_LAS unsigned char*)lds, g, S, E, tid);
        }
        SEAM(pb + 7);
        if (IN(pb + 8)) { PHASE_IDS
            pg8::Gemm g{HB, (const bf16*)(ws + WS_W2) + (size_t)l * DM * FF, MTOK, DM, FF}; pg8::StaticOrder S; S.init(MTOK, DM, G, bx);
            pg8::EpiRes E{a.out, a.out, mod_l + 5 * 1024, (l == 0) ? XN : (bf16*)nullptr, ROWSS + (size_t)2 * MTOK, a.in[5] + DM, mod + (size_t)8 * 6144 + 1 * 1024};
            pg8::gemm_phase<pg8::EpiRes, pg8::StaticOrder, true, true>((PG8_LAS unsigned char*)lds, g, S, E, tid);
        }
        if (l == 0) SEAM(pb + 8);
    }
#undef IN
#undef SEAM
}

extern "C" void kernel_launch(void* const* d_in, const int* in_sizes, int n_in, void* d_out, int out_size, void* d_ws, size_t ws_size, hipStream_t stream) {
    static int grid = 0;
    if (grid == 0) {
        if (n_in != 18 || out_size != MTOK * DM || ws_size < WS_END) { fprintf(stderr, "kernel_launch: unexpected shapes (n_in %d out %d ws %zu)\n", n_in, out_size, ws_size); grid = -1; return; }
        int dev = 0, cus = 0, per_cu = 0;
        hipGetDevice(&dev); hipDeviceGetAttribute(&cus, hipDeviceAttributeMultiprocessorCount, dev);
        if (hipFuncSetAttribute((const void*)hybrid_fwd, hipFuncAttributeMaxDynamicSharedMemorySize, LDS_BYTES) != hipSuccess) { fprintf(stderr, "kernel_launch: hipFuncSetAttribute failed\n"); grid = -1; return; }
        if (hipOccupancyMaxActiveBlocksPerMultiprocessor(&per_cu, (const void*)hybrid_fwd, NWAVES * 64, LDS_BYTES) != hipSuccess || per_cu < 1) { fprintf(stderr, "kernel_launch: occupancy query says %d\n", per_cu); per_cu = 1; }
        (void)hipGetLastError();
        grid = cus * per_cu;
    }
    if (grid < 0) return;
    if (hipMemsetAsync((char*)d_ws + WS_CTL, 0, CTL_ZERO_BYTES, stream) != hipSuccess) { fprintf(stderr, "kernel_launch: memset failed\n"); return; }
    Args a{};
    for (int i = 0; i < 18; ++i) a.in[i] = (const float*)d_in[i];
    a.out = (float*)d_out; a.ws = (unsigned char*)d_ws;
#if MK_PER_PHASE
    for (int p = 0; p < N_PHASES; ++p) { a.ph_lo = p; a.ph_hi = p + 1; void* args[] = {&a};
        hipError_t e = hipLaunchCooperativeKernel((const void*)hybrid_fwd, dim3(grid), dim3(NWAVES * 64), args, LDS_BYTES, stream);
        if (e != hipSuccess) { fprintf(stderr, "cooperative launch failed (phase %d): %s (grid %d)\n", p, hipGetErrorString(e), grid); break; } }
#else
    a.ph_lo = 0; a.ph_hi = N_PHASES; void* args[] = {&a};
    hipError_t e = hipLaunchCooperativeKernel((const void*)hybrid_fwd, dim3(grid), dim3(NWAVES * 64), args, LDS_BYTES, stream);
    if (e != hipSuccess) fprintf(stderr, "cooperative launch failed: %s (grid %d)\n", hipGetErrorString(e), grid);
#endif
}
```

Before: 4.763 ms.

## Compact MoBA Q/K into a dense buffer and double-buffer attention K/V loads

The normed and rotated MoBA Q/K now go to a separate compact buffer with a 512-element row pitch instead of being written back in place into the 2816-wide projection. Select, past and own therefore read denser rows. The stick-breaking and MoBA-own loops gain ping-pong K/V prefetch, and moba_past prefetches next-block masks and hoists its QM load. moba_own alternates query-tile order to balance causal work, the residual epilogue batches base loads two rows at a time, and the modulation prologue loads 32 weights per step. These extra buffers and prefetches raise workspace and register pressure.

New measurement: 4.693 ms. Within noise of the previous version (-1.5%).

```diff
diff --git a/kernel.hip b/kernel.hip
--- a/kernel.hip
+++ b/kernel.hip
@@ -115,17 +115,25 @@
 #pragma unroll
         for (int ai = 0; ai < 2; ++ai)
 #pragma unroll
-            for (int m = 0; m < 4; ++m) { const int row = u.pm * BM + ai * HALF + wr * 64 + m * 16 + fr; const size_t off = (size_t)row * 1024 + col0; float ss = 0.f;
-#pragma unroll
-                for (int bj = 0; bj < 2; ++bj) {
-                    const f32x4 b0 = *(const f32x4*)(base + off + bj * HALF), b1 = *(const f32x4*)(base + off + bj * HALF + 4);
-                    const f32x4 o0 = b0 + gv[bj][0] * acc[ai][bj][m][0], o1 = b1 + gv[bj][1] * acc[ai][bj][m][1];
-                    *(f32x4*)(out + off + bj * HALF) = o0; *(f32x4*)(out + off + bj * HALF + 4) = o1;
-                    if (xn) { const f32x4 y0 = o0 * gs[bj][0], y1 = o1 * gs[bj][1];
-                        u32x4 w; w.x = cvt_pk_bf16(y0[0], y0[1]); w.y = cvt_pk_bf16(y0[2], y0[3]); w.z = cvt_pk_bf16(y1[0], y1[1]); w.w = cvt_pk_bf16(y1[2], y1[3]);
-                        *(u32x4*)(xn + off + bj * HALF) = w;
-                        ss += ((o0[0] * o0[0] + o0[1] * o0[1]) + (o0[2] * o0[2] + o0[3] * o0[3])) + ((o1[0] * o1[0] + o1[1] * o1[1]) + (o1[2] * o1[2] + o1[3] * o1[3])); } }
-                if (xn) { ss += __shfl_xor(ss, 16); ss += __shfl_xor(ss, 32); if (fq == 0) atomicAdd(rowss + row, ss); } }
+            for (int mp = 0; mp < 4; mp += 2) {
+                f32x4 pre[2][2][2];
+#pragma unroll
+                for (int mm = 0; mm < 2; ++mm) { const size_t off = (size_t)(u.pm * BM + ai * HALF + wr * 64 + (mp + mm) * 16 + fr) * 1024 + col0;
+#pragma unroll
+                    for (int bj = 0; bj < 2; ++bj) { pre[mm][bj][0] = *(const f32x4*)(base + off + bj * HALF); pre[mm][bj][1] = *(const f32x4*)(base + off + bj * HALF + 4); } }
+                asm volatile("" ::: "memory");
+#pragma unroll
+                for (int mm = 0; mm < 2; ++mm) { const int m = mp + mm; const int row = u.pm * BM + ai * HALF + wr * 64 + m * 16 + fr; const size_t off = (size_t)row * 1024 + col0; float ss = 0.f;
+#pragma unroll
+                    for (int bj = 0; bj < 2; ++bj) {
+                        const f32x4 o0 = pre[mm][bj][0] + gv[bj][0] * acc[ai][bj][m][0], o1 = pre[mm][bj][1] + gv[bj][1] * acc[ai][bj][m][1];
+                        *(f32x4*)(out + off + bj * HALF) = o0; *(f32x4*)(out + off + bj * HALF + 4) = o1;
+                        if (xn) { const f32x4 y0 = o0 * gs[bj][0], y1 = o1 * gs[bj][1];
+                            u32x4 w; w.x = cvt_pk_bf16(y0[0], y0[1]); w.y = cvt_pk_bf16(y0[2], y0[3]); w.z = cvt_pk_bf16(y1[0], y1[1]); w.w = cvt_pk_bf16(y1[2], y1[3]);
+                            *(u32x4*)(xn + off + bj * HALF) = w;
+                            ss += ((o0[0] * o0[0] + o0[1] * o0[1]) + (o0[2] * o0[2] + o0[3] * o0[3])) + ((o1[0] * o1[0] + o1[1] * o1[1]) + (o1[2] * o1[2] + o1[3] * o1[3])); } }
+                    if (xn) { ss += __shfl_xor(ss, 16); ss += __shfl_xor(ss, 32); if (fq == 0) atomicAdd(rowss + row, ss); } }
+            }
     }
 };
 template <class Epi, class Sched, bool ALIGN_EPI = false, bool SP2 = false>
@@ -257,9 +265,10 @@
 constexpr size_t WS_VTSB = 50 * MiB, WS_VTMB = 82 * MiB;
 constexpr size_t WS_XN = 128 * MiB, WS_Y = 256 * MiB, WS_PROJ = 384 * MiB;
 constexpr size_t WS_POUT = WS_XN;
-constexpr size_t WS_PML = 896 * MiB, WS_QM = 904 * MiB, WS_SQ = 906 * MiB, WS_ROWSS = 908 * MiB, WS_BIAS2 = 909 * MiB, WS_END = 910 * MiB;
+constexpr size_t WS_PML = 896 * MiB, WS_QM = 904 * MiB, WS_SQ = 906 * MiB, WS_ROWSS = 908 * MiB, WS_BIAS2 = 909 * MiB, WS_QK2 = 910 * MiB, WS_END = 974 * MiB;
 constexpr int LDS_BYTES = 135168;
 constexpr int N_PHASES = 18;
+constexpr int QKP = 512;
 constexpr int BIAS2_L = 8 * INW + 8 * FF;
 
 typedef unsigned short bf16;
@@ -314,10 +323,14 @@
             float acc[8];
 #pragma unroll
             for (int b = 0; b < 8; ++b) acc[b] = 0.f;
-            for (int k = wave * 128; k < wave * 128 + 128; k += 4) {
-                const float w0 = W[(size_t)k * 6144], w1 = W[(size_t)(k + 1) * 6144], w2 = W[(size_t)(k + 2) * 6144], w3 = W[(size_t)(k + 3) * 6144];
-#pragma unroll
-                for (int b = 0; b < 8; ++b) { const f32x4 cv = *(const f32x4*)(cact + b * 1024 + k); acc[b] += cv.x * w0 + cv.y * w1 + cv.z * w2 + cv.w * w3; }
+            for (int k0 = wave * 128; k0 < wave * 128 + 128; k0 += 32) {
+                float wv[32];
+#pragma unroll
+                for (int i = 0; i < 32; ++i) wv[i] = W[(size_t)(k0 + i) * 6144];
+#pragma unroll
+                for (int i = 0; i < 32; i += 4)
+#pragma unroll
+                    for (int b = 0; b < 8; ++b) { const f32x4 cv = *(const f32x4*)(cact + b * 1024 + k0 + i); acc[b] += cv.x * wv[i] + cv.y * wv[i + 1] + cv.z * wv[i + 2] + cv.w * wv[i + 3]; }
             }
 #pragma unroll
             for (int b = 0; b < 8; ++b) red[(wave * 8 + b) * 64 + lane] = acc[b];
@@ -382,7 +395,7 @@
         if (lane == 0) outp[(size_t)b * N + n] = acc; }
 }
 
-__device__ __forceinline__ void sc_item(const bf16* proj, bf16* Y, const float* wsc, int item, int tid) {
+__device__ __forceinline__ void sc_item(const bf16* __restrict__ proj, bf16* __restrict__ Y, const float* __restrict__ wsc, int item, int tid) {
     const int cgp = tid & 31, ts = tid >> 5;
     float w[3][8];
 #pragma unroll
@@ -410,7 +423,7 @@
     }
 }
 
-__device__ __forceinline__ void cf_item(const bf16* proj, bf16* Y, const float* wcc, const float* bcc, const float* gcl, const float* bcl, unsigned char* lds, int item, int tid, int lane, int wave) {
+__device__ __forceinline__ void cf_item(const bf16* __restrict__ proj, bf16* __restrict__ Y, const float* __restrict__ wcc, const float* __restrict__ bcc, const float* __restrict__ gcl, const float* __restrict__ bcl, unsigned char* lds, int item, int tid, int lane, int wave) {
     float* U = (float*)lds;
     float* CO = (float*)(lds + 62 * 256 * 4);
     const int r0 = item * 32, t0 = r0 & (SEQ - 1);
@@ -459,7 +472,7 @@
 }
 
 constexpr float C2 = 0.125f * 1.4426950408889634f;
-__device__ __forceinline__ void prep_item(bf16* proj, const int* positions, const float* gq, const float* gk, float* kmean, unsigned char* lds, int item, int tid) {
+__device__ __forceinline__ void prep_item(const bf16* __restrict__ proj, bf16* __restrict__ qk2, const int* __restrict__ positions, const float* gq, const float* gk, float* kmean, unsigned char* lds, int item, int tid) {
     f32x2* cs = (f32x2*)lds;
     float* kacc = (float*)(lds + 4096);
     const int b = item >> 5, n = item & 31;
@@ -478,7 +491,8 @@
         __syncthreads();
 #pragma unroll
         for (int which = 0; which < 2; ++which) {
-            bf16* ptr = proj + (size_t)(rowb + tk) * INW + (which ? 1792 : 1536) + h * 64 + j * 8;
+            const bf16* ptr = proj + (size_t)(rowb + tk) * INW + (which ? 1792 : 1536) + h * 64 + j * 8;
+            bf16* optr = qk2 + (size_t)(rowb + tk) * QKP + which * 256 + h * 64 + j * 8;
             float v[8]; unpack8(*(const u32x4*)ptr, v);
             float ss = 0.f;
 #pragma unroll
@@ -496,7 +510,7 @@
 #pragma unroll
                 for (int e = 0; e < 8; ++e) ksum[e] += o[e];
             }
-            *(u32x4*)ptr = pack8(o);
+            *(u32x4*)optr = pack8(o);
         }
         __syncthreads();
     }
@@ -513,8 +527,8 @@
 __device__ __forceinline__ constexpr int crow(int r, int hi) { return (r & 3) + 8 * (r >> 2) + 4 * hi; }
 constexpr float NEG = -1e30f;
 
-__device__ __forceinline__ void load_k(bf16x8 (&kf)[4], const bf16* Kb, int key0, int lane) {
-    const bf16* p = Kb + (size_t)(key0 + kperm(lane & 31)) * INW + (lane >> 5) * 8;
+template <int PITCH = INW> __device__ __forceinline__ void load_k(bf16x8 (&kf)[4], const bf16* Kb, int key0, int lane) {
+    const bf16* p = Kb + (size_t)(key0 + kperm(lane & 31)) * PITCH + (lane >> 5) * 8;
 #pragma unroll
     for (int kk = 0; kk < 4; ++kk) kf[kk] = *(const bf16x8*)(p + 16 * kk);
 }
@@ -522,8 +536,8 @@
     const bf16* p = VTb + (size_t)(lane & 31) * SEQ + key0 + 8 * (lane >> 5);
     vf[0] = *(const bf16x8*)p; vf[1] = *(const bf16x8*)(p + 16); vf[2] = *(const bf16x8*)(p + 32 * SEQ); vf[3] = *(const bf16x8*)(p + 32 * SEQ + 16);
 }
-__device__ __forceinline__ void load_q(bf16x8 (&qf)[4], const bf16* Qrow0, int lane) {
-    const bf16* p = Qrow0 + (size_t)(lane & 31) * INW + 8 * (lane >> 5);
+template <int PITCH = INW> __device__ __forceinline__ void load_q(bf16x8 (&qf)[4], const bf16* Qrow0, int lane) {
+    const bf16* p = Qrow0 + (size_t)(lane & 31) * PITCH + 8 * (lane >> 5);
 #pragma unroll
     for (int kk = 0; kk < 4; ++kk) qf[kk] = *(const bf16x8*)(p + 16 * kk);
 }
@@ -575,12 +589,16 @@
     const bf16* VTb = vt + (size_t)bh * 64 * SEQ;
     bf16x8 q[4]; load_q(q, Qb + (size_t)q0r * INW, lane);
     f32x16 o[2] = {}; float c = 0.f;
-    bf16x8 kf[4], vf[4];
+    bf16x8 kf[4], vf[4], kg[4], vg[4];
     load_k(kf, Kb, q0r, lane); load_v(vf, VTb, q0r, lane);
+    if (q0r >= 32) { load_k(kg, Kb, q0r - 32, lane); load_v(vg, VTb, q0r - 32, lane); }
     sb_qt<true>(kf, vf, q, o, c, ql, hi);
-    for (int key0 = q0r - 32; key0 >= 0; key0 -= 32) {
+    for (int key0 = q0r - 32; key0 >= 0; key0 -= 64) {
         if (__all(c < SBTH)) break;
-        load_k(kf, Kb, key0, lane); load_v(vf, VTb, key0, lane);
+        if (key0 >= 32) { load_k(kf, Kb, key0 - 32, lane); load_v(vf, VTb, key0 - 32, lane); }
+        sb_qt<false>(kg, vg, q, o, c, ql, hi);
+        if (key0 < 32 || __all(c < SBTH)) break;
+        if (key0 >= 64) { load_k(kg, Kb, key0 - 64, lane); load_v(vg, VTb, key0 - 64, lane); }
         sb_qt<false>(kf, vf, q, o, c, ql, hi);
     }
     store_o(Y + (size_t)(b * SEQ + q0r) * DM + 256 + h * 64, o, 1.f, lane);
@@ -634,9 +652,9 @@
 }
 __device__ __forceinline__ void moba_select(const bf16* proj, const float* kmean, unsigned* QM, unsigned long long* SQ, int bh, int chunk, int lane) {
     const int b = bh >> 2, h = bh & 3, qstart = chunk * 64, own = chunk >> 2;
-    const bf16* Qb = proj + (size_t)b * SEQ * INW + 1536 + h * 64;
+    const bf16* Qb = proj + (size_t)b * SEQ * QKP + h * 64;
     unsigned m0 = 0u, m1 = 0u;
-    if (own > 0) { bf16x8 q0[4], q1[4]; load_q(q0, Qb + (size_t)qstart * INW, lane); load_q(q1, Qb + (size_t)(qstart + 32) * INW, lane);
+    if (own > 0) { bf16x8 q0[4], q1[4]; load_q<QKP>(q0, Qb + (size_t)qstart * QKP, lane); load_q<QKP>(q1, Qb + (size_t)(qstart + 32) * QKP, lane);
         m0 = topk_mask(kmean + (size_t)bh * 32 * 64, q0, own, lane); m1 = topk_mask(kmean + (size_t)bh * 32 * 64, q1, own, lane); }
     if (lane < 32) { QM[(size_t)bh * SEQ + qstart + lane] = m0; QM[(size_t)bh * SEQ + qstart + 32 + lane] = m1; }
     unsigned long long mine = 0ull;
@@ -656,15 +674,16 @@
 }
 __device__ __forceinline__ void moba_past(const bf16* proj, const bf16* vt, const unsigned* QM, const unsigned long long* SQ, bf16* POUT, f32x2* PML, int bh, int w, int lane) {
     const int b = bh >> 2, h = bh & 3, hi = lane >> 5, ql = lane & 31;
-    const bf16* Qb = proj + (size_t)b * SEQ * INW + 1536 + h * 64;
-    const bf16* Kb = proj + (size_t)b * SEQ * INW + 1792 + h * 64;
+    const bf16* Qb = proj + (size_t)b * SEQ * QKP + h * 64;
+    const bf16* Kb = proj + (size_t)b * SEQ * QKP + 256 + h * 64;
     const bf16* VTb = vt + (size_t)bh * 64 * SEQ;
     const unsigned long long* sq = SQ + (size_t)bh * 128 * 32;
     int gbase = 0;
+    const int c0 = 2 * lane;
+    unsigned long long nm0 = (c0 >= 4) ? sq[c0 * 32] : 0ull, nm1 = (c0 + 1 >= 4) ? sq[(c0 + 1) * 32] : 0ull;
     for (int n = 0; n < 31; ++n) {
-        const int c0 = 2 * lane;
-        const unsigned long long m0 = (c0 >= 4 * (n + 1)) ? sq[c0 * 32 + n] : 0ull;
-        const unsigned long long m1 = (c0 + 1 >= 4 * (n + 1)) ? sq[(c0 + 1) * 32 + n] : 0ull;
+        const unsigned long long m0 = nm0, m1 = nm1;
+        if (n + 1 < 31) { nm0 = (c0 >= 4 * (n + 2)) ? sq[c0 * 32 + n + 1] : 0ull; nm1 = (c0 + 1 >= 4 * (n + 2)) ? sq[(c0 + 1) * 32 + n + 1] : 0ull; }
         const int cA = __popcll(m0), tot = cA + __popcll(m1);
         int incl = tot;
 #pragma unroll
@@ -673,7 +692,7 @@
         const int ntile = (T + 31) >> 5;
         for (int k = (w - gbase) & 63; k < ntile; k += 64) {
             bf16x8 kf[4], vf[4], kg[4], vg[4];
-            load_k(kf, Kb, n * 256, lane); load_v(vf, VTb, n * 256, lane);
+            load_k<QKP>(kf, Kb, n * 256, lane); load_v(vf, VTb, n * 256, lane);
             const int p = 32 * k + ql;
             unsigned long long cand = __ballot(tot > 0 && ex < 32 * k + 32 && ex + tot > 32 * k);
             int qidx = (n + 1) * 256;
@@ -687,19 +706,20 @@
                     qidx = ch * 64 + select_nth(mm, r); }
             }
             const bool valid = p < T;
+            const unsigned qm = QM[(size_t)bh * SEQ + qidx];
             bf16x8 q[4];
-            { const bf16* qp = Qb + (size_t)qidx * INW + 8 * hi;
+            { const bf16* qp = Qb + (size_t)qidx * QKP + 8 * hi;
 #pragma unroll
               for (int kk = 0; kk < 4; ++kk) q[kk] = *(const bf16x8*)(qp + 16 * kk); }
             f32x16 o[2] = {}; float mref = NEG, lsum = 0.f;
             for (int t = 0; t < 8; t += 2) {
-                load_k(kg, Kb, n * 256 + 32 * (t + 1), lane); load_v(vg, VTb, n * 256 + 32 * (t + 1), lane);
+                load_k<QKP>(kg, Kb, n * 256 + 32 * (t + 1), lane); load_v(vg, VTb, n * 256 + 32 * (t + 1), lane);
                 mb_qt<1>(kf, vf, q, o, mref, lsum, true, ql, hi);
-                if (t + 2 < 8) { load_k(kf, Kb, n * 256 + 32 * (t + 2), lane); load_v(vf, VTb, n * 256 + 32 * (t + 2), lane); }
+                if (t + 2 < 8) { load_k<QKP>(kf, Kb, n * 256 + 32 * (t + 2), lane); load_v(vf, VTb, n * 256 + 32 * (t + 2), lane); }
                 mb_qt<1>(kg, vg, q, o, mref, lsum, true, ql, hi);
             }
             lsum += __shfl_xor(lsum, 32);
-            if (valid) { const unsigned qm = QM[(size_t)bh * SEQ + qidx]; const int slot = __popc(qm & ((1u << n) - 1u));
+            if (valid) { const int slot = __popc(qm & ((1u << n) - 1u));
                 const size_t pi = ((size_t)bh * SEQ + qidx) * 3 + slot;
                 store_o_p(POUT + pi * 64 + 4 * hi, o, 1.f / lsum);
                 if (hi == 0) PML[pi] = (f32x2){mref, lsum}; }
@@ -709,15 +729,23 @@
 }
 __device__ __forceinline__ void moba_own(const bf16* proj, const bf16* vt, const bf16* POUT, const f32x2* PML, bf16* Y, int bh, int qt, int lane) {
     const int b = bh >> 2, h = bh & 3, hi = lane >> 5, ql = lane & 31, q0r = qt * 32, own = qt >> 3;
-    const bf16* Qb = proj + (size_t)b * SEQ * INW + 1536 + h * 64;
-    const bf16* Kb = proj + (size_t)b * SEQ * INW + 1792 + h * 64;
+    const bf16* Qb = proj + (size_t)b * SEQ * QKP + h * 64;
+    const bf16* Kb = proj + (size_t)b * SEQ * QKP + 256 + h * 64;
     const bf16* VTb = vt + (size_t)bh * 64 * SEQ;
-    bf16x8 q[4]; load_q(q, Qb + (size_t)q0r * INW, lane);
+    bf16x8 q[4]; load_q<QKP>(q, Qb + (size_t)q0r * QKP, lane);
     f32x16 o[2] = {}; float mref = NEG, lsum = 0.f;
-    bf16x8 kf[4], vf[4];
-    load_k(kf, Kb, q0r, lane); load_v(vf, VTb, q0r, lane);
+    bf16x8 kf[4], vf[4], kg[4], vg[4];
+    load_k<QKP>(kf, Kb, q0r, lane); load_v(vf, VTb, q0r, lane);
+    const int kb0 = own * 256;
+    if (kb0 < q0r) { load_k<QKP>(kg, Kb, kb0, lane); load_v(vg, VTb, kb0, lane); }
     mb_qt<2>(kf, vf, q, o, mref, lsum, true, ql, hi);
-    for (int key0 = own * 256; key0 < q0r; key0 += 32) { load_k(kf, Kb, key0, lane); load_v(vf, VTb, key0, lane); mb_qt<1>(kf, vf, q, o, mref, lsum, true, ql, hi); }
+    for (int key0 = kb0; key0 < q0r; key0 += 64) {
+        if (key0 + 32 < q0r) { load_k<QKP>(kf, Kb, key0 + 32, lane); load_v(vf, VTb, key0 + 32, lane); }
+        mb_qt<1>(kg, vg, q, o, mref, lsum, true, ql, hi);
+        if (key0 + 32 >= q0r) break;
+        if (key0 + 64 < q0r) { load_k<QKP>(kg, Kb, key0 + 64, lane); load_v(vg, VTb, key0 + 64, lane); }
+        mb_qt<1>(kf, vf, q, o, mref, lsum, true, ql, hi);
+    }
     lsum += __shfl_xor(lsum, 32);
     const int ns = own < 3 ? own : 3;
     const size_t pi = ((size_t)bh * SEQ + q0r + ql) * 3;
@@ -822,6 +850,7 @@
     float* kmean = (float*)(ws + WS_KMEAN);
     bf16* XN = (bf16*)(ws + WS_XN); bf16* Yb = (bf16*)(ws + WS_Y); bf16* PROJ = (bf16*)(ws + WS_PROJ); bf16* HB = (bf16*)(ws + WS_PROJ);
     bf16* VTSB = (bf16*)(ws + WS_VTSB); bf16* VTMB = (bf16*)(ws + WS_VTMB);
+    bf16* QK2 = (bf16*)(ws + WS_QK2);
     float* ROWSS = (float*)(ws + WS_ROWSS); float* BIAS2 = (float*)(ws + WS_BIAS2);
     bf16* POUT = (bf16*)(ws + WS_POUT); f32x2* PML = (f32x2*)(ws + WS_PML); unsigned* QM = (unsigned*)(ws + WS_QM); unsigned long long* SQ = (unsigned long long*)(ws + WS_SQ);
     const int lo = a.ph_lo, hi_ = a.ph_hi; (void)lo; (void)hi_;
@@ -859,7 +888,7 @@
         SEAM(pb + 1);
         if (IN(pb + 2)) { PHASE_IDS
 #ifndef NO_PREP
-            for (int it = bx; it < 256; it += G) prep_item(PROJ, (const int*)a.in[2], a.in[12] + l * 64, a.in[13] + l * 64, kmean, lds, it, tid);
+            for (int it = bx; it < 256; it += G) prep_item(PROJ, QK2, (const int*)a.in[2], a.in[12] + l * 64, a.in[13] + l * 64, kmean, lds, it, tid);
 #endif
 #ifndef NO_CF
             for (int it = bx; it < MTOK / 32; it += G) cf_item(PROJ, Yb, a.in[8] + l * 31 * 256, a.in[9] + l * 256, a.in[10] + l * 256, a.in[11] + l * 256, lds, it, tid, lane, wave);
@@ -874,19 +903,20 @@
         SEAM(pb + 2);
         if (IN(pb + 3)) { PHASE_IDS
 #ifndef NO_MOBA
-            for (int it = vcu * NWAVES + wave; it < 32 * 128; it += NGW) moba_select(PROJ, kmean, QM, SQ, it >> 7, it & 127, lane);
+            for (int it = vcu * NWAVES + wave; it < 32 * 128; it += NGW) moba_select(QK2, kmean, QM, SQ, it >> 7, it & 127, lane);
 #endif
         }
         SEAM(pb + 3);
         if (IN(pb + 4)) { PHASE_IDS
 #ifndef NO_MOBA
-            for (int wi = vcu * NWAVES + wave; wi < 32 * 64; wi += NGW) moba_past(PROJ, VTMB, QM, SQ, POUT, PML, wi >> 6, wi & 63, lane);
+            for (int wi = vcu * NWAVES + wave; wi < 32 * 64; wi += NGW) moba_past(QK2, VTMB, QM, SQ, POUT, PML, wi >> 6, wi & 63, lane);
 #endif
         }
         SEAM(pb + 4);
         if (IN(pb + 5)) { PHASE_IDS
 #ifndef NO_MOBA
-            for (int it = vcu * NWAVES + wave; it < 32 * 256; it += NGW) moba_own(PROJ, VTMB, POUT, PML, Yb, it >> 8, it & 255, lane);
+            for (int it = vcu * NWAVES + wave, kq = 0; it < 32 * 256; it += NGW, ++kq) { const int qt = (kq & 1) ? 255 - (it & 255) : (it & 255);
+                moba_own(QK2, VTMB, POUT, PML, Yb, it >> 8, qt, lane); }
 #endif
         }
         SEAM(pb + 5);
```
